# Kernel tuning notes

Hardware: AMD Instinct MI355X
Metric: run time of the kernel (lower is better)

## Reference

```python
"""Two layers of a hybrid diffusion / flow-matching backbone: one context pass and one denoising step sharing the same weights.

Each layer is a single adaLN-modulated mixer sub-layer with sandwich RMSNorm. One combined input projection is partitioned into three parallel head groups that all read the same normalised input:
  A) multi-scale pooling mixer: 4 channel groups, centred windows 2/4/8/16, mean minus self, per-group linear map, per-channel scale
  B) GQA softmax attention: per-head q/k RMSNorm, 2-D axial rotary on latent tokens only, 128-query blocks
  C) bidirectional gated DeltaNet: centred short conv on q/k/v, per-head decay, chunked delta rule, one scan per direction
Each branch output is multiplied by SiLU of its own gate slice. The gated branches are concatenated and sent through one output projection.
Context tokens are modulated by c_ctx and read only context tokens. Latent tokens are modulated by c. In the latent pass:
  - latent queries attend in one softmax to all latent keys plus all cached context keys;
  - each latent DeltaNet scan starts from its own direction's final context state.

Inputs:
  x_prompt     (BATCH, SEQ, D_MODEL)          context tokens of the new requests
  x_sample     (DEC_BATCH, DEC_SEQ, D_MODEL)  noisy latent tokens (grid rows = DEC_SEQ // GRID_W)
  cache_attn_k (DEC_BATCH, DEPTH, PAST_LEN, N_KV_HEADS, HEAD_DIM)  cached context keys (after k-RMSNorm, no position)
  cache_attn_v (DEC_BATCH, DEPTH, PAST_LEN, N_KV_HEADS, HEAD_DIM)  cached context values
  state_delta  (DEC_BATCH, DEPTH, 2, N_DELTA_HEADS, HEAD_DIM, HEAD_DIM)  final context DeltaNet states [fwd, bwd]
  c            (DEC_BATCH, D_MODEL)   conditioning vector of the denoising requests
  c_ctx        (D_MODEL,)             learned context modulation vector
  followed by the weights.

Outputs: the tuple (y_prompt, y_sample, new_attn_k, new_attn_v, new_state_delta) with
  y_prompt        (BATCH, SEQ, D_MODEL)
  y_sample        (DEC_BATCH, DEC_SEQ, D_MODEL)
  new_attn_k      (BATCH, DEPTH, SEQ, N_KV_HEADS, HEAD_DIM)
  new_attn_v      (BATCH, DEPTH, SEQ, N_KV_HEADS, HEAD_DIM)
  new_state_delta (BATCH, DEPTH, 2, N_DELTA_HEADS, HEAD_DIM, HEAD_DIM)
"""
import math
import jax, jax.numpy as jnp
from jax import lax
import numpy as np

D_MODEL = 1024
BATCH = 32
SEQ = 256
DEPTH = 2
DEC_BATCH = 4
DEC_SEQ = 4096
PAST_LEN = 256

GRID_W = 64
HEAD_DIM = 64
D_POOL = D_MODEL // 4
D_ATTN = D_MODEL // 2
D_DELTA = D_MODEL // 4
D_MIX = D_POOL + D_ATTN + D_DELTA
POOL_WINDOWS = (2, 4, 8, 16)
N_POOL_GROUPS = 4
POOL_GROUP_DIM = D_POOL // N_POOL_GROUPS
N_Q_HEADS = D_ATTN // HEAD_DIM
N_KV_HEADS = 2
Q_PER_KV = N_Q_HEADS // N_KV_HEADS
D_KV = N_KV_HEADS * HEAD_DIM
N_DELTA_HEADS = D_DELTA // HEAD_DIM
CONV_K = 4
CHUNK = 64
Q_BLOCK = 128
ROPE_THETA = 10000.0
EPS = 1e-6
IN_WIDTHS = (D_POOL, D_POOL, D_ATTN, D_KV, D_KV, D_ATTN, 3 * D_DELTA, 2 * N_DELTA_HEADS, 2 * N_DELTA_HEADS, D_DELTA)
D_IN = sum(IN_WIDTHS)


def rmsnorm(x, g):
    xf = x.astype(jnp.float32)
    y = xf * lax.rsqrt(jnp.mean(xf * xf, axis=-1, keepdims=True) + EPS)
    return (y * g.astype(jnp.float32)).astype(x.dtype)


def l2norm(x):
    xf = x.astype(jnp.float32)
    return xf * lax.rsqrt(jnp.sum(xf * xf, axis=-1, keepdims=True) + EPS)


def centred_mean_minus_self(u, w):
    L = u.shape[1]
    uf = u.astype(jnp.float32)
    cs = jnp.concatenate([jnp.zeros_like(uf[:, :1]), jnp.cumsum(uf, axis=1)], axis=1)
    t = jnp.arange(L)
    lo = jnp.clip(t - w // 2, 0, L)
    hi = jnp.clip(t - w // 2 + w, 0, L)
    cnt = (hi - lo).astype(jnp.float32)[None, :, None]
    return ((cs[:, hi] - cs[:, lo]) / cnt).astype(u.dtype) - u


def pool_mixer(u, pool_w, pool_scale):
    B, L, _ = u.shape
    ug = u.reshape(B, L, N_POOL_GROUPS, POOL_GROUP_DIM)
    pooled = jnp.stack([centred_mean_minus_self(ug[:, :, g], POOL_WINDOWS[g]) for g in range(N_POOL_GROUPS)], axis=2)
    out = jnp.einsum('blgc,gcd->blgd', pooled, pool_w).reshape(B, L, D_POOL)
    return out * pool_scale


def axial_rope(num_tokens):
    rows = num_tokens // GRID_W
    row = jnp.repeat(jnp.arange(rows, dtype=jnp.float32), GRID_W)
    col = (jnp.arange(rows * GRID_W) % GRID_W).astype(jnp.float32)
    axis_dim = HEAD_DIM // 2
    inv = ROPE_THETA ** (-jnp.arange(0, axis_dim, 2, dtype=jnp.float32) / axis_dim)
    ang = jnp.concatenate([row[:, None] * inv, col[:, None] * inv], axis=-1)
    return jnp.cos(ang), jnp.sin(ang)


def apply_rope(x, cos, sin):
    xf = x.astype(jnp.float32).reshape(x.shape[:-1] + (HEAD_DIM // 2, 2))
    x1, x2 = xf[..., 0], xf[..., 1]
    c = cos[None, :, None, :]
    s = sin[None, :, None, :]
    out = jnp.stack([x1 * c - x2 * s, x1 * s + x2 * c], axis=-1)
    return out.reshape(x.shape).astype(x.dtype)


def block_attention(q, k, v):
    B, Lq = q.shape[:2]
    nb = Lq // Q_BLOCK
    qb = q.reshape(B, nb, Q_BLOCK, N_KV_HEADS, Q_PER_KV, HEAD_DIM).transpose(1, 0, 2, 3, 4, 5)
    scale = HEAD_DIM ** -0.5

    def one_block(qblk):
        s = jnp.einsum('bqkgd,bskd->bkgqs', qblk, k, preferred_element_type=jnp.float32) * scale
        p = jax.nn.softmax(s, axis=-1).astype(v.dtype)
        return jnp.einsum('bkgqs,bskd->bqkgd', p, v)

    o = lax.map(one_block, qb)
    return o.transpose(1, 0, 2, 3, 4, 5).reshape(B, Lq, D_ATTN)


def centred_depthwise_conv(x, w):
    C = x.shape[-1]
    return lax.conv_general_dilated(
        x, w[:, None, :].astype(x.dtype), window_strides=(1,),
        padding=[(CONV_K // 2, CONV_K - 1 - CONV_K // 2)],
        dimension_numbers=('NWC', 'WIO', 'NWC'), feature_group_count=C)


def gated_delta_chunked(q, k, v, g, beta, s0):
    """Gated delta rule S_t = a_t S_{t-1}(I - b_t k_t k_t^T) + b_t k_t v_t^T, o_t = S_t^T q_t, in chunks.
    q, k: (B, L, H, DK) unit norm; v: (B, L, H, DV); g: (B, L, H) log decay; beta: (B, L, H); s0: (B, H, DK, DV)."""
    B, L, H, DK = q.shape
    DV = v.shape[-1]
    n = L // CHUNK
    f32 = jnp.float32

    def chunks(t):
        t = t.astype(f32).reshape((B, n, CHUNK, H) + t.shape[3:])
        return jnp.moveaxis(jnp.moveaxis(t, 1, 0), 3, 2)

    q = chunks(q) * DK ** -0.5
    k = chunks(k)
    v = chunks(v)
    g = chunks(g)
    beta = chunks(beta)
    gc = jnp.cumsum(g, axis=-1)
    idx = jnp.arange(CHUNK)
    incl = idx[:, None] >= idx[None, :]
    strict = idx[:, None] > idx[None, :]
    diff = gc[..., :, None] - gc[..., None, :]
    decay = jnp.where(incl, jnp.exp(jnp.where(incl, diff, 0.0)), 0.0)
    kb = k * beta[..., None]
    lower = jnp.where(strict, jnp.einsum('nbhid,nbhjd->nbhij', kb, k) * decay, 0.0)
    a = lower + jnp.eye(CHUNK, dtype=f32)
    u = lax.linalg.triangular_solve(a, v * beta[..., None], left_side=True, lower=True, unit_diagonal=True)
    w = lax.linalg.triangular_solve(a, kb * jnp.exp(gc)[..., None], left_side=True, lower=True, unit_diagonal=True)
    attn = jnp.einsum('nbhid,nbhjd->nbhij', q, k) * decay
    qg = q * jnp.exp(gc)[..., None]
    g_last = gc[..., -1]
    kdec = k * jnp.exp(g_last[..., None] - gc)[..., None]

    def step(S, inp):
        w_i, u_i, qg_i, a_i, kd_i, gl_i = inp
        v_new = u_i - jnp.einsum('bhck,bhkv->bhcv', w_i, S)
        o = jnp.einsum('bhck,bhkv->bhcv', qg_i, S) + jnp.einsum('bhij,bhjv->bhiv', a_i, v_new)
        S = S * jnp.exp(gl_i)[..., None, None] + jnp.einsum('bhck,bhcv->bhkv', kd_i, v_new)
        return S, o

    S, o = lax.scan(step, s0.astype(f32), (w, u, qg, attn, kdec, g_last))
    o = jnp.swapaxes(jnp.moveaxis(o, 0, 1), 2, 3).reshape(B, L, H, DV)
    return o, S


def trunk_layer(x, cond, w_mod, b_mod, norm_pre, norm_post, w_in, w_out, pool_w, pool_scale,
                q_norm, k_norm, conv_w, a_log, dt_bias, o_norm, ctx_k=None, ctx_v=None, ctx_state=None):
    B, L, _ = x.shape
    latent = ctx_k is not None
    mod = (jnp.dot(jax.nn.silu(cond), w_mod) + b_mod)[:, None, :]
    shift, scale, gate = jnp.split(mod, 3, axis=-1)
    h = rmsnorm(x, norm_pre) * (1 + scale) + shift
    z = jnp.einsum('bld,de->ble', h, w_in)
    points = np.cumsum(IN_WIDTHS)[:-1].tolist()
    u_pool, g_pool, q, k, v, g_attn, qkv_d, b_d, a_d, g_delta = jnp.split(z, points, axis=-1)

    o_pool = pool_mixer(u_pool, pool_w, pool_scale)

    q = rmsnorm(q.reshape(B, L, N_Q_HEADS, HEAD_DIM), q_norm)
    k = rmsnorm(k.reshape(B, L, N_KV_HEADS, HEAD_DIM), k_norm)
    v = v.reshape(B, L, N_KV_HEADS, HEAD_DIM)
    if latent:
        cos, sin = axial_rope(L)
        q_r = apply_rope(q, cos, sin)
        k_all = jnp.concatenate([apply_rope(k, cos, sin), ctx_k.astype(k.dtype)], axis=1)
        v_all = jnp.concatenate([v, ctx_v.astype(v.dtype)], axis=1)
    else:
        q_r, k_all, v_all = q, k, v
    o_attn = block_attention(q_r, k_all, v_all)

    qkv_d = jax.nn.silu(centred_depthwise_conv(qkv_d, conv_w))
    qd, kd, vd = jnp.split(qkv_d, 3, axis=-1)
    qd = l2norm(qd.reshape(B, L, N_DELTA_HEADS, HEAD_DIM))
    kd = l2norm(kd.reshape(B, L, N_DELTA_HEADS, HEAD_DIM))
    vd = vd.reshape(B, L, N_DELTA_HEADS, HEAD_DIM)
    beta = jax.nn.sigmoid(b_d.astype(jnp.float32)).reshape(B, L, 2, N_DELTA_HEADS)
    g = -jnp.exp(a_log.astype(jnp.float32)) * jax.nn.softplus(
        a_d.astype(jnp.float32).reshape(B, L, 2, N_DELTA_HEADS) + dt_bias.astype(jnp.float32))
    if latent:
        s0 = ctx_state
    else:
        s0 = jnp.zeros((B, 2, N_DELTA_HEADS, HEAD_DIM, HEAD_DIM), jnp.float32)
    o_f, s_f = gated_delta_chunked(qd, kd, vd, g[:, :, 0], beta[:, :, 0], s0[:, 0])
    o_b, s_b = gated_delta_chunked(jnp.flip(qd, 1), jnp.flip(kd, 1), jnp.flip(vd, 1),
                                   jnp.flip(g[:, :, 1], 1), jnp.flip(beta[:, :, 1], 1), s0[:, 1])
    o_delta = rmsnorm(o_f + jnp.flip(o_b, 1), o_norm).reshape(B, L, D_DELTA).astype(x.dtype)

    gates = jax.nn.silu(jnp.concatenate([g_pool, g_attn, g_delta], axis=-1))
    branches = jnp.concatenate([o_pool.astype(x.dtype), o_attn.astype(x.dtype), o_delta], axis=-1)
    y = jnp.einsum('ble,ed->bld', gates * branches, w_out)
    x = x + gate * rmsnorm(y, norm_post)
    if latent:
        return x
    return x, k, v, jnp.stack([s_f, s_b], axis=1).astype(x.dtype)


def setup_inputs(seed: int = 0) -> dict:
    key = jax.random.key(seed)
    ks = jax.random.split(key, 24)
    f32 = jnp.float32

    def nrm(k, shape, s):
        return jax.random.normal(k, shape, f32) * s

    x_prompt = nrm(ks[0], (BATCH, SEQ, D_MODEL), 1.0)
    x_sample = nrm(ks[1], (DEC_BATCH, DEC_SEQ, D_MODEL), 1.0)
    cache_attn_k = nrm(ks[2], (DEC_BATCH, DEPTH, PAST_LEN, N_KV_HEADS, HEAD_DIM), 1.0)
    cache_attn_v = nrm(ks[3], (DEC_BATCH, DEPTH, PAST_LEN, N_KV_HEADS, HEAD_DIM), 1.0)
    state_delta = nrm(ks[4], (DEC_BATCH, DEPTH, 2, N_DELTA_HEADS, HEAD_DIM, HEAD_DIM), HEAD_DIM ** -0.5)
    c = nrm(ks[5], (DEC_BATCH, D_MODEL), 1.0)
    c_ctx = nrm(ks[6], (D_MODEL,), 1.0)
    w_mod = nrm(ks[7], (DEPTH, D_MODEL, 3 * D_MODEL), 0.5 * D_MODEL ** -0.5)
    b_mod = nrm(ks[8], (DEPTH, 3 * D_MODEL), 0.01)
    norm_pre = 1.0 + nrm(ks[9], (DEPTH, D_MODEL), 0.02)
    norm_post = 1.0 + nrm(ks[10], (DEPTH, D_MODEL), 0.02)
    w_in = nrm(ks[11], (DEPTH, D_MODEL, D_IN), D_MODEL ** -0.5)
    w_out = nrm(ks[12], (DEPTH, D_MIX, D_MODEL), D_MIX ** -0.5)
    pool_w = nrm(ks[13], (DEPTH, N_POOL_GROUPS, POOL_GROUP_DIM, POOL_GROUP_DIM), POOL_GROUP_DIM ** -0.5)
    pool_scale = 1.0 + nrm(ks[14], (DEPTH, D_POOL), 0.02)
    q_norm = 1.0 + nrm(ks[15], (DEPTH, HEAD_DIM), 0.02)
    k_norm = 1.0 + nrm(ks[16], (DEPTH, HEAD_DIM), 0.02)
    conv_w = nrm(ks[17], (DEPTH, CONV_K, 3 * D_DELTA), CONV_K ** -0.5)
    a_log = jnp.log(jax.random.uniform(ks[18], (DEPTH, 2, N_DELTA_HEADS), f32, 1.0, 16.0))
    dt = jnp.exp(jax.random.uniform(ks[19], (DEPTH, 2, N_DELTA_HEADS), f32, math.log(1e-3), math.log(1e-1)))
    dt_bias = dt + jnp.log(-jnp.expm1(-dt))
    o_norm = 1.0 + nrm(ks[20], (DEPTH, HEAD_DIM), 0.02)
    return {"x_prompt": x_prompt, "x_sample": x_sample, "cache_attn_k": cache_attn_k,
            "cache_attn_v": cache_attn_v, "state_delta": state_delta, "c": c, "c_ctx": c_ctx,
            "w_mod": w_mod, "b_mod": b_mod, "norm_pre": norm_pre, "norm_post": norm_post,
            "w_in": w_in, "w_out": w_out, "pool_w": pool_w, "pool_scale": pool_scale,
            "q_norm": q_norm, "k_norm": k_norm, "conv_w": conv_w, "a_log": a_log,
            "dt_bias": dt_bias, "o_norm": o_norm}


def reference(x_prompt, x_sample, cache_attn_k, cache_attn_v, state_delta, c, c_ctx,
              w_mod, b_mod, norm_pre, norm_post, w_in, w_out, pool_w, pool_scale,
              q_norm, k_norm, conv_w, a_log, dt_bias, o_norm):
    ctx_cond = c_ctx[None, :]
    hp = x_prompt
    hs = x_sample
    new_k, new_v, new_s = [], [], []
    for l in range(DEPTH):
        lw = (w_mod[l], b_mod[l], norm_pre[l], norm_post[l], w_in[l], w_out[l], pool_w[l], pool_scale[l],
              q_norm[l], k_norm[l], conv_w[l], a_log[l], dt_bias[l], o_norm[l])
        hp, k_l, v_l, s_l = trunk_layer(hp, ctx_cond, *lw)
        hs = trunk_layer(hs, c, *lw, ctx_k=cache_attn_k[:, l], ctx_v=cache_attn_v[:, l],
                         ctx_state=state_delta[:, l])
        new_k.append(k_l)
        new_v.append(v_l)
        new_s.append(s_l)
    new_attn_k = jnp.stack(new_k, axis=1)
    new_attn_v = jnp.stack(new_v, axis=1)
    new_state_delta = jnp.stack(new_s, axis=1)
    return (hp, hs, new_attn_k, new_attn_v, new_state_delta)
```

## Files before the change

### kernel.hip

```cpp
#include <hip/hip_runtime.h>
#include <hip/hip_cooperative_groups.h>
#include <hip/hip_bf16.h>
#include <cstdio>
#include <cstdint>
#include <cmath>
namespace cg = cooperative_groups;
constexpr int NWAVES = 8;
constexpr int DMOD = 1024, NPR = 8192, NSM = 16384, NTOK = 24576, NIN = 3072;
constexpr float EPS = 1e-6f;
constexpr size_t MiB = 1u << 20;
constexpr size_t WS_CTL = 0, CTL_ZERO_BYTES = 64 * 1024;
constexpr size_t WS_WIN = 1 * MiB;
constexpr size_t WS_WOUT = 13 * MiB;
constexpr size_t WS_POOLW = 17 * MiB;
constexpr size_t WS_MOD = 17 * MiB + 128 * 1024;
constexpr size_t WS_ROPE = 17 * MiB + 256 * 1024;
constexpr size_t WS_BG = 18 * MiB;
constexpr size_t WS_SS = 18 * MiB + 1536 * 1024;
constexpr size_t WS_X2 = 21 * MiB;
constexpr size_t WS_Z = 69 * MiB;
constexpr size_t WS_R4 = 117 * MiB;
constexpr size_t WS_H = WS_R4, WS_DN = WS_R4;
constexpr size_t WS_Q = WS_R4 + 96 * MiB, WS_KP = WS_R4 + 120 * MiB, WS_VP = WS_R4 + 122 * MiB, WS_KS = WS_R4 + 124 * MiB, WS_VS = WS_R4 + 129 * MiB, WS_END = WS_R4 + 134 * MiB;
static_assert(WS_END <= 256 * MiB, "ws map");
constexpr int CW_BAR = 1024;
constexpr size_t OUT_Y = 0, OUT_K = 25165824, OUT_V = 27262976, OUT_S = 29360128;
constexpr int RING_BYTES = 152576;
constexpr int MISC_OFF = RING_BYTES, LDS_BYTES = RING_BYTES + 512;

namespace pg8 {
#define PG8_LAS __attribute__((address_space(3)))
typedef unsigned short bf16_t;
typedef short bf16x8 __attribute__((ext_vector_type(8)));
typedef float f32x4 __attribute__((ext_vector_type(4)));
typedef unsigned u32x4 __attribute__((ext_vector_type(4)));
constexpr int BM = 256, BK = 64, HALF = 128, HTB = HALF * BK * 2  , STAGE_BYTES = 8 * HTB, NXCD = 8, WGM = 8;

__host__ __device__ __forceinline__ int lds_byte(int r, int c) { const int st = (r >> 4) * 2 + (c >> 5), rr = r & 15, cc = c & 31, ob = rr * 64 + cc * 2; return st * 1024 + (ob ^ (((ob >> 9) & 1) << 5)); }
__host__ __device__ __forceinline__ void stage_rc(int b, int& R, int& C) { const int st = b / 1024, sb = b % 1024, swz = sb ^ (((sb >> 9) & 1) << 5); R = (st >> 1) * 16 + swz / 64; C = (st & 1) * 32 + (swz % 64) / 2; }
__host__ __device__ __forceinline__ int perm32(int rho) { const int n = rho >> 4, i = rho & 15; return 8 * (i >> 2) + 4 * n + (i & 3); }

struct Unit { int pm, pn; };
struct Gemm { const bf16_t* A; const bf16_t* Bt; int M, N, K; };

struct StaticOrder {
    int nM, nN, nwg, G, c;
    __host__ __device__ void init(int M, int N, int G_, int c_) { nM = M / BM; nN = N / BM; nwg = nM * nN; G = G_; c = c_; }
    __host__ __device__ bool next(int i, Unit& u) const {
        const long L = (long)i * G + c; if (L >= nwg) return false;
        int wgid = (int)L; { const int q = nwg / NXCD, r = nwg % NXCD, xcd = wgid % NXCD, off = wgid / NXCD; wgid = (xcd < r ? xcd * (q + 1) : r * (q + 1) + (xcd - r) * q) + off; }
        const int nig = WGM * nN, gid = wgid / nig, fm = gid * WGM, gsz = (nM - fm) < WGM ? (nM - fm) : WGM;
        u.pm = fm + ((wgid % nig) % gsz); u.pn = (wgid % nig) / gsz; return true;
    }
    __device__ __forceinline__ void a_ready(const Unit&) const {}
    __device__ __forceinline__ void done(const Unit&) const {}
};

struct PaOrder {
    int x, j, r0, nr;
    __device__ __forceinline__ bool next(int i, Unit& u) const {
        if (i >= nr) return false;
        const int p = (r0 + i) * 32 + j, ci = p / 12; u.pm = 12 * x + (p - 12 * ci); u.pn = ci < 5 ? ci + 2 : (ci < 7 ? ci - 5 : ci); return true; }
    __device__ __forceinline__ void a_ready(const Unit&) const {}
    __device__ __forceinline__ void done(const Unit&) const {}
};
struct OneSched {
    int pm, pn;
    __device__ __forceinline__ bool next(int i, Unit& u) const { if (i > 0) return false; u.pm = pm; u.pn = pn; return true; }
    __device__ __forceinline__ void a_ready(const Unit&) const {}
    __device__ __forceinline__ void done(const Unit&) const {}
};

__device__ __forceinline__ unsigned cvt_pk_bf16(float lo, float hi) { unsigned r; asm volatile("v_cvt_pk_bf16_f32 %0, %1, %2" : "=v"(r) : "v"(lo), "v"(hi)); return r; }
typedef float f32x2 __attribute__((ext_vector_type(2)));
__device__ __forceinline__ float silu_f(float x) { return x * __builtin_amdgcn_rcpf(1.0f + __builtin_amdgcn_exp2f(-1.4426950408889634f * x)); }
__device__ __forceinline__ float softplus_f(float x) { return fmaxf(x, 0.f) + log1pf(__expf(-fabsf(x))); }
__device__ __forceinline__ u32x4 pack8(const float (&v)[8]) { u32x4 w; w.x = cvt_pk_bf16(v[0], v[1]); w.y = cvt_pk_bf16(v[2], v[3]); w.z = cvt_pk_bf16(v[4], v[5]); w.w = cvt_pk_bf16(v[6], v[7]); return w; }
struct EpiIn {
    static constexpr bool PERM = true, AFTER_DRAIN = false;
    unsigned char* ws; float* outK; float* outV;
    const PG8_LAS float* tab;
    int nostore;
    __device__ __forceinline__ void operator()(const f32x4 (&acc)[2][2][4][2], const Unit& u, int wr, int wc, int fr_in, int fq_in) const {
        int fr = fr_in, fq = fq_in; asm volatile("" : "+v"(fr), "+v"(fq));
        const int pn = u.pn, pm = u.pm;
        const int rowb = pm * BM + wr * 64 + fr;
        if (pn == 0 || pn == 1 || (pn >= 5 && pn != 11)) {
            bf16_t* dst; int colb; bool act;
            if (pn == 0) { dst = (bf16_t*)(ws + WS_Z); colb = 0; act = false; }
            else if (pn >= 7 && pn <= 9) { dst = (bf16_t*)(ws + WS_Z); colb = 256 + (pn - 7) * 256; act = false; }
            else if (pn == 1) { dst = (bf16_t*)(ws + WS_X2); colb = 0; act = true; }
            else if (pn == 10) { dst = (bf16_t*)(ws + WS_X2); colb = 768; act = true; }
            else { dst = (bf16_t*)(ws + WS_X2); colb = 256 + (pn - 5) * 256; act = true; }
            colb += 64 * wc + 8 * fq;
#pragma unroll
            for (int ai = 0; ai < 2; ++ai)
#pragma unroll
                for (int m = 0; m < 4; ++m) { bf16_t* rowp = dst + (size_t)(rowb + ai * HALF + m * 16) * 1024 + colb;
#pragma unroll
                    for (int bj = 0; bj < 2; ++bj) { float v[8];
#pragma unroll
                        for (int e = 0; e < 8; ++e) { const float x = acc[ai][bj][m][e >> 2][e & 3]; v[e] = act ? silu_f(x) : x; }
                        if (!nostore) { *(u32x4*)(rowp + bj * 32) = pack8(v); } } }
        } else if (pn == 11) {
            if (wc == 0 && fq < 2) {
                float* BG = (float*)(ws + WS_BG);
                f32x4 na[2], db[2];
#pragma unroll
                for (int n = 0; n < 2; ++n) { const f32x4 a = *(const PG8_LAS f32x4*)(tab + 2176 + 4 * n); db[n] = *(const PG8_LAS f32x4*)(tab + 2184 + 4 * n);
#pragma unroll
                    for (int e = 0; e < 4; ++e) na[n][e] = -__builtin_amdgcn_exp2f(1.4426950408889634f * a[e]); }
#pragma unroll
                for (int ai = 0; ai < 2; ++ai)
#pragma unroll
                    for (int m = 0; m < 4; ++m) { const int row = rowb + ai * HALF + m * 16; float* bp = BG + (size_t)row * 16 + 8 * fq;
#pragma unroll
                        for (int n = 0; n < 2; ++n) { const f32x4 v = acc[ai][0][m][n]; f32x4 o;
#pragma unroll
                            for (int e = 0; e < 4; ++e) {
                                const float sg = __builtin_amdgcn_rcpf(1.0f + __builtin_amdgcn_exp2f(-1.4426950408889634f * v[e]));
                                const float x = v[e] + db[n][e];
                                const float sp = fmaxf(x, 0.f) + 0.6931471805599453f * __builtin_amdgcn_logf(1.0f + __builtin_amdgcn_exp2f(-1.4426950408889634f * fabsf(x)));
                                o[e] = fq == 0 ? sg : na[n][e] * sp; }
                            if (!nostore) { *(f32x4*)(bp + 4 * n) = o; } } }
            }
        } else {
            const bool isq = (pn != 4), isk = (pn == 4 && wc < 2), latent = (pm >= 32), nrm = isq || isk, roped = latent && nrm;
            const PG8_LAS float* nw = tab + (isq ? 2048 : 2112); const PG8_LAS float* rope = tab;
            const float osc = isq ? 0.125f * 1.4426950408889634f : 1.0f;
            const int kvh = wc & 1;
#pragma unroll
            for (int ai = 0; ai < 2; ++ai)
#pragma unroll
                for (int m = 0; m < 4; ++m) {
                    const int row = rowb + ai * HALF + m * 16;
                    float rinv = 1.0f;
                    if (nrm) { float ss = 0.f;
#pragma unroll
                        for (int bj = 0; bj < 2; ++bj)
#pragma unroll
                            for (int n = 0; n < 2; ++n) { const f32x4 x = acc[ai][bj][m][n]; ss += (x[0] * x[0] + x[1] * x[1]) + (x[2] * x[2] + x[3] * x[3]); }
                        ss += __shfl_xor(ss, 16); ss += __shfl_xor(ss, 32);
                        rinv = rsqrtf(ss * (1.0f / 64.0f) + 1e-6f) * osc; }
                    const int t = latent ? ((row - 8192) & 4095) : (row & 255);
#pragma unroll
                    for (int bj = 0; bj < 2; ++bj) {
                        float v[8];
#pragma unroll
                        for (int e = 0; e < 8; ++e) v[e] = acc[ai][bj][m][e >> 2][e & 3];
                        if (nrm) { const f32x4 g0 = *(const PG8_LAS f32x4*)(nw + 32 * bj + 8 * fq), g1 = *(const PG8_LAS f32x4*)(nw + 32 * bj + 8 * fq + 4);
#pragma unroll
                            for (int e = 0; e < 4; ++e) { v[e] = v[e] * rinv * g0[e]; v[4 + e] = v[4 + e] * rinv * g1[e]; } }
                        if (roped) { const int pos = bj ? (t & 63) : (t >> 6);
                            const f32x4 c4 = *(const PG8_LAS f32x4*)(rope + pos * 16 + 4 * fq), s4 = *(const PG8_LAS f32x4*)(rope + 1024 + pos * 16 + 4 * fq);
#pragma unroll
                            for (int p = 0; p < 4; ++p) { const float x1 = v[2 * p], x2 = v[2 * p + 1]; v[2 * p] = x1 * c4[p] - x2 * s4[p]; v[2 * p + 1] = x1 * s4[p] + x2 * c4[p]; } }
                        if (isq) {
                            if (!nostore) { *(u32x4*)((bf16_t*)(ws + WS_Q) + (size_t)row * 512 + ((pn - 2) * 4 + wc) * 64 + 8 * fq + bj * 32) = pack8(v); }
                        } else if (!latent) {
                            const int b = row >> 8;
                            float* op = (isk ? outK : outV) + (size_t)b * (2 * 256 * 128) + (size_t)t * 128 + kvh * 64 + 8 * fq + bj * 32;
                            if (!nostore) { *(f32x4*)op = (f32x4){v[0], v[1], v[2], v[3]}; *(f32x4*)(op + 4) = (f32x4){v[4], v[5], v[6], v[7]}; }
                            if (!nostore) { *(u32x4*)((bf16_t*)(ws + (isk ? WS_KP : WS_VP)) + (size_t)row * 128 + kvh * 64 + 8 * fq + bj * 32) = pack8(v); }
                        } else {
                            const int b = (row - 8192) >> 12;
                            if (!nostore) { *(u32x4*)((bf16_t*)(ws + (isk ? WS_KS : WS_VS)) + ((size_t)b * 4352 + t) * 128 + kvh * 64 + 8 * fq + bj * 32) = pack8(v); }
                        }
                    }
                }
        }
    }
};
struct EpiOut {
    static constexpr bool PERM = true, AFTER_DRAIN = false;
    bf16_t* Y; float* SS;
    __device__ __forceinline__ void operator()(const f32x4 (&acc)[2][2][4][2], const Unit& u, int wr, int wc, int fr_in, int fq_in) const {
        int fr = fr_in, fq = fq_in; asm volatile("" : "+v"(fr), "+v"(fq));
        const int rowb = u.pm * BM + wr * 64 + fr, colb = u.pn * BM + wc * 32 + 8 * fq;
#pragma unroll
        for (int ai = 0; ai < 2; ++ai)
#pragma unroll
            for (int m = 0; m < 4; ++m) { const int row = rowb + ai * HALF + m * 16; bf16_t* rowp = Y + (size_t)row * 1024 + colb; float ss = 0.f;
#pragma unroll
                for (int bj = 0; bj < 2; ++bj) { const f32x4 v0 = acc[ai][bj][m][0], v1 = acc[ai][bj][m][1];
                    ss += (v0[0] * v0[0] + v0[1] * v0[1]) + (v0[2] * v0[2] + v0[3] * v0[3]) + (v1[0] * v1[0] + v1[1] * v1[1]) + (v1[2] * v1[2] + v1[3] * v1[3]);
                    u32x4 w; w.x = cvt_pk_bf16(v0[0], v0[1]); w.y = cvt_pk_bf16(v0[2], v0[3]); w.z = cvt_pk_bf16(v1[0], v1[1]); w.w = cvt_pk_bf16(v1[2], v1[3]);
                    *(u32x4*)(rowp + bj * HALF) = w; }
                ss += __shfl_xor(ss, 16); ss += __shfl_xor(ss, 32);
                if (fq == 0) SS[(size_t)row * 16 + u.pn * 4 + wc] = ss; }
    }
};

struct EpiNull {
    static constexpr bool PERM = true, AFTER_DRAIN = false;
    float* sink;
    __device__ __forceinline__ void operator()(const f32x4 (&acc)[2][2][4][2], const Unit& u, int wr, int wc, int fr, int fq) const {
        float s = 0.f;
#pragma unroll
        for (int ai = 0; ai < 2; ++ai)
#pragma unroll
            for (int bj = 0; bj < 2; ++bj)
#pragma unroll
                for (int m = 0; m < 4; ++m)
#pragma unroll
                    for (int n = 0; n < 2; ++n) s += (acc[ai][bj][m][n][0] + acc[ai][bj][m][n][1]) + (acc[ai][bj][m][n][2] + acc[ai][bj][m][n][3]);
        if (s != s) sink[u.pm * 12 + u.pn] = s;
    }
};

template <class Epi, class Sched, bool ALIGN_EPI = false, bool SP2 = false>
__device__ __forceinline__ void gemm_phase(PG8_LAS unsigned char* lds, const Gemm g, const Sched& S, const Epi& E) {
    int tid_l = threadIdx.x; asm volatile("" : "+v"(tid_l));
    const int tid = tid_l, wid = __builtin_amdgcn_readfirstlane(tid >> 6), lane = tid & 63, wr = wid >> 2, wc = wid & 3, fr = lane & 15, fq = lane >> 4;
    const int K = g.K, nt = K / BK;
    unsigned voffA[2], voffB[2];
#pragma unroll
    for (int i = 0; i < 2; ++i) { int R, C; stage_rc(tid * 16 + i * 8192, R, C); const int Rb = Epi::PERM ? ((R & ~31) + perm32(R & 31)) : R;
        voffA[i] = (unsigned)(R * K + C) * 2u; voffB[i] = (unsigned)(Rb * K + C) * 2u; }
    const size_t kstep = (size_t)(BK * 2);
    const size_t hstep = (size_t)HALF * K * 2;
    const size_t tstep = 2 * hstep;
    const unsigned ldsw = (unsigned)wid * 1024u;
    const int aoff = lds_byte(wr * 64 + fr, fq * 8), boff = lds_byte(wc * 32 + fr, fq * 8);
#define PG8_SA(b, h) (((b) * 2 + (h)) * HTB)
#define PG8_SB(b, h) ((4 + (b) * 2 + (h)) * HTB)
#define PG8_STAGE(bufoff, gbase, voff) do { _Pragma("unroll") for (int _i = 0; _i < 2; ++_i) \
        __builtin_amdgcn_global_load_lds((const unsigned*)((const char*)(gbase) + (voff)[_i]), (PG8_LAS unsigned*)(lds + (bufoff) + ldsw + _i * 8192), 16, 0, 0); } while (0)
#define PG8_LDA(dst, b, h) do { _Pragma("unroll") for (int m = 0; m < 4; ++m) _Pragma("unroll") for (int k = 0; k < 2; ++k) dst[m][k] = *(const PG8_LAS bf16x8*)(lds + PG8_SA(b, h) + aoff + m * 2048 + k * 1024); } while (0)
#define PG8_LDB(dst, b, h) do { _Pragma("unroll") for (int n = 0; n < 2; ++n) _Pragma("unroll") for (int k = 0; k < 2; ++k) dst[n][k] = *(const PG8_LAS bf16x8*)(lds + PG8_SB(b, h) + boff + n * 2048 + k * 1024); } while (0)
#define PG8_MMA(ai, bj, At, Bt) do { __builtin_amdgcn_s_setprio(1); _Pragma("unroll") for (int m = 0; m < 4; ++m) _Pragma("unroll") for (int n = 0; n < 2; ++n) _Pragma("unroll") for (int k = 0; k < 2; ++k) \
        acc[ai][bj][m][n] = __builtin_amdgcn_mfma_f32_16x16x32_bf16(Bt[n][k], At[m][k], acc[ai][bj][m][n], 0, 0, 0); __builtin_amdgcn_s_setprio(0); } while (0)
#define PG8_WAIT_V(n) asm volatile("s_waitcnt vmcnt(" #n ")" ::: "memory")
#define PG8_WAIT_L(n) asm volatile("s_waitcnt lgkmcnt(" #n ")" ::: "memory")
#define PG8_BAR __builtin_amdgcn_s_barrier()
#define PG8_SCHED __builtin_amdgcn_sched_barrier(0)
    Unit cur, nxt; int ui = 0;
    if (!S.next(0, cur)) return;
    f32x4 acc[2][2][4][2];
#pragma unroll
    for (int a = 0; a < 2; ++a)
#pragma unroll
        for (int b = 0; b < 2; ++b)
#pragma unroll
            for (int m = 0; m < 4; ++m)
#pragma unroll
                for (int n = 0; n < 2; ++n) acc[a][b][m][n] = (f32x4){0.f, 0.f, 0.f, 0.f};
    bf16x8 At[4][2], B0[2][2], B1[2][2];
    const char* cA = (const char*)g.A + (size_t)cur.pm * tstep; const char* cB = (const char*)g.Bt + (size_t)cur.pn * tstep;
    S.a_ready(cur);
    if constexpr (SP2) {
        PG8_STAGE(PG8_SB(0, 0), cB, voffB); PG8_STAGE(PG8_SB(0, 1), cB + hstep, voffB); PG8_STAGE(PG8_SA(0, 0), cA, voffA); PG8_STAGE(PG8_SA(0, 1), cA + hstep, voffA);
        if (wr == 1) PG8_BAR;
        PG8_WAIT_V(2); PG8_BAR;
        PG8_STAGE(PG8_SB(1, 0), cB + kstep, voffB); PG8_STAGE(PG8_SA(1, 0), cA + kstep, voffA); PG8_STAGE(PG8_SB(1, 1), cB + hstep + kstep, voffB);
        PG8_WAIT_V(6); PG8_BAR;
    } else {
        PG8_STAGE(PG8_SB(0, 0), cB, voffB); PG8_STAGE(PG8_SA(0, 0), cA, voffA); PG8_STAGE(PG8_SB(0, 1), cB + hstep, voffB); PG8_STAGE(PG8_SA(0, 1), cA + hstep, voffA);
        if (wr == 1) PG8_BAR;
        PG8_WAIT_V(4); PG8_BAR;
        PG8_STAGE(PG8_SB(1, 0), cB + kstep, voffB); PG8_STAGE(PG8_SA(1, 0), cA + kstep, voffA); PG8_STAGE(PG8_SB(1, 1), cB + hstep + kstep, voffB);
        PG8_WAIT_V(6); PG8_BAR;
    }
    for (;;) {
        const bool has_next = S.next(ui + 1, nxt);
        const char* nA = has_next ? (const char*)g.A + (size_t)nxt.pm * tstep : cA; const char* nB = has_next ? (const char*)g.Bt + (size_t)nxt.pn * tstep : cB;
        for (int t = 0; t < nt; t += 2) {
            const bool last = (t == nt - 2);
            const char* a1 = cA + (size_t)(t + 1) * kstep;
            const char* a2 = last ? nA : cA + (size_t)(t + 2) * kstep; const char* b2 = last ? nB : cB + (size_t)(t + 2) * kstep;
            const char* a3 = a2 + kstep; const char* b3 = b2 + kstep;
            if (last && has_next) S.a_ready(nxt);
            if constexpr (SP2) {
            PG8_LDB(B0, 0, 0); PG8_LDB(B1, 0, 1); PG8_SCHED; PG8_LDA(At, 0, 0); PG8_STAGE(PG8_SA(1, 1), a1 + hstep, voffA);
            PG8_WAIT_V(8); PG8_WAIT_L(0); PG8_BAR; PG8_MMA(0, 0, At, B0); PG8_MMA(0, 1, At, B1); PG8_BAR; PG8_SCHED;
            PG8_LDA(At, 0, 1); PG8_STAGE(PG8_SB(0, 0), b2, voffB); PG8_STAGE(PG8_SB(0, 1), b2 + hstep, voffB); PG8_STAGE(PG8_SA(0, 0), a2, voffA);
            PG8_WAIT_V(8); PG8_WAIT_L(0); PG8_BAR; PG8_MMA(1, 0, At, B0); PG8_MMA(1, 1, At, B1); PG8_BAR; PG8_SCHED;
            PG8_LDB(B0, 1, 0); PG8_LDB(B1, 1, 1); PG8_SCHED; PG8_LDA(At, 1, 0); PG8_STAGE(PG8_SA(0, 1), a2 + hstep, voffA);
            PG8_WAIT_V(8); PG8_WAIT_L(0); PG8_BAR; PG8_MMA(0, 0, At, B0); PG8_MMA(0, 1, At, B1); PG8_BAR; PG8_SCHED;
            PG8_LDA(At, 1, 1); PG8_STAGE(PG8_SB(1, 0), b3, voffB); PG8_STAGE(PG8_SB(1, 1), b3 + hstep, voffB); PG8_STAGE(PG8_SA(1, 0), a3, voffA);
            PG8_WAIT_V(8); PG8_WAIT_L(0); PG8_BAR; PG8_MMA(1, 0, At, B0); PG8_MMA(1, 1, At, B1); PG8_BAR; PG8_SCHED;
            } else {
            PG8_LDB(B0, 0, 0); PG8_SCHED; PG8_LDA(At, 0, 0); PG8_STAGE(PG8_SA(1, 1), a1 + hstep, voffA);
            PG8_WAIT_L(8); PG8_BAR; PG8_WAIT_L(0); PG8_MMA(0, 0, At, B0); PG8_BAR; PG8_SCHED;
            PG8_LDB(B1, 0, 1); PG8_STAGE(PG8_SB(0, 0), b2, voffB);
            PG8_BAR; PG8_WAIT_L(0); PG8_MMA(0, 1, At, B1); PG8_BAR;
            PG8_LDA(At, 0, 1); PG8_STAGE(PG8_SA(0, 0), a2, voffA);
            PG8_BAR; PG8_WAIT_L(0); PG8_MMA(1, 0, At, B0); PG8_BAR; PG8_SCHED;
            PG8_STAGE(PG8_SB(0, 1), b2 + hstep, voffB);
            PG8_WAIT_V(6); PG8_BAR; PG8_MMA(1, 1, At, B1); PG8_BAR;
            PG8_LDB(B0, 1, 0); PG8_SCHED; PG8_LDA(At, 1, 0); PG8_STAGE(PG8_SA(0, 1), a2 + hstep, voffA);
            PG8_WAIT_L(8); PG8_BAR; PG8_WAIT_L(0); PG8_MMA(0, 0, At, B0); PG8_BAR; PG8_SCHED;
            PG8_LDB(B1, 1, 1); PG8_STAGE(PG8_SB(1, 0), b3, voffB);
            PG8_BAR; PG8_WAIT_L(0); PG8_MMA(0, 1, At, B1); PG8_BAR;
            PG8_LDA(At, 1, 1); PG8_STAGE(PG8_SA(1, 0), a3, voffA);
            PG8_BAR; PG8_WAIT_L(0); PG8_MMA(1, 0, At, B0); PG8_BAR; PG8_SCHED;
            PG8_STAGE(PG8_SB(1, 1), b3 + hstep, voffB);
            PG8_WAIT_V(6); PG8_BAR; PG8_MMA(1, 1, At, B1); PG8_BAR;
            }
        }
        if constexpr (ALIGN_EPI) { if (wr == 0) PG8_BAR; }
        if constexpr (!Epi::AFTER_DRAIN) { E(acc, cur, wr, wc, fr, fq); S.done(cur); }
        if (!has_next) break;
#pragma unroll
        for (int a = 0; a < 2; ++a)
#pragma unroll
            for (int b = 0; b < 2; ++b)
#pragma unroll
                for (int m = 0; m < 4; ++m)
#pragma unroll
                    for (int n = 0; n < 2; ++n) acc[a][b][m][n] = (f32x4){0.f, 0.f, 0.f, 0.f};
        cur = nxt; cA = nA; cB = nB; ++ui;
        if constexpr (ALIGN_EPI) { if (wr == 1) PG8_BAR; }
    }
    PG8_WAIT_V(0);
    if constexpr (!ALIGN_EPI) { if (wr == 0) PG8_BAR; }
    PG8_BAR;
    if constexpr (Epi::AFTER_DRAIN) { E.fused(acc, cur, wr, wc, fr, fq, lds, wid, lane); S.done(cur); }
#undef PG8_SA
#undef PG8_SB
#undef PG8_STAGE
#undef PG8_LDA
#undef PG8_LDB
#undef PG8_MMA
#undef PG8_WAIT_V
#undef PG8_WAIT_L
#undef PG8_BAR
#undef PG8_SCHED
}
}

namespace attn_body {
using bf16=__hip_bfloat16;
using bf16x8=__attribute__((ext_vector_type(8)))short;
using s16x4=__attribute__((ext_vector_type(4)))short;
using f32x16=__attribute__((ext_vector_type(16)))float;
using u32x4=__attribute__((ext_vector_type(4)))unsigned;
constexpr int D=64;
constexpr int NW=8,QBLK=32,QB=QBLK*NW,KVBLK=64;
constexpr int ATTN_UNIT_ROWS=QB;
__device__ __forceinline__ int crow(int r,int hi){return (r&3)+8*(r>>2)+4*hi;}
#define SBAR() __builtin_amdgcn_sched_barrier(0)
constexpr int NSLOT=3, SLOTB=8192;
constexpr int LDS_K=0, LDS_V=NSLOT*SLOTB, LDS_WS=2*NSLOT*SLOTB, LDS_OST=LDS_WS+NW*64*4, LDS_BYTES=LDS_OST+NW*4096;
constexpr float C2=0.125f*1.4426950408889634f;
__device__ __forceinline__ void glds16(const void*gsrc,unsigned lds_dst){unsigned keep;
  asm volatile("s_mov_b32 %0, m0\n\ts_mov_b32 m0, %2\n\ts_nop 0\n\tglobal_load_lds_dwordx4 %1, off\n\ts_mov_b32 m0, %0":"=&s"(keep):"v"(gsrc),"s"(lds_dst):"memory");}
__device__ __forceinline__ float max3f(float a,float b,float c){float r;asm("v_max3_f32 %0, %1, %2, %3":"=v"(r):"v"(a),"v"(b),"v"(c));return r;}
__device__ __forceinline__ float max2f(float a,float b){float r;asm("v_max_f32_e32 %0, %1, %2":"=v"(r):"v"(a),"v"(b));return r;}
__device__ __forceinline__ float fadd_s(float a,float b){float r;asm("v_add_f32_e32 %0, %1, %2":"=v"(r):"v"(a),"v"(b));return r;}
__device__ __forceinline__ float fsub_s(float a,float b){float r;asm("v_sub_f32_e32 %0, %1, %2":"=v"(r):"v"(a),"v"(b));return r;}
typedef float f32x2_t __attribute__((ext_vector_type(2))); typedef __bf16 bf16x2_t __attribute__((ext_vector_type(2)));
__device__ __forceinline__ unsigned cvtpk_s(float lo,float hi){f32x2_t v={lo,hi};bf16x2_t b=__builtin_convertvector(v,bf16x2_t);return __builtin_bit_cast(unsigned,b);}
#define WAIT_BAR(N) asm volatile("s_waitcnt vmcnt(" #N ") lgkmcnt(0)\n\ts_barrier":::"memory")

__device__ __forceinline__ void qkt(f32x16&p0,f32x16&p1,const char*Kslot,const bf16x8*qr,const f32x16&negm,int r32,int hi){
  const int kb0=r32*128+(((r32&7)^hi)<<4);
  #pragma unroll
  for(int d0=0;d0<4;++d0){
    const bf16x8 b0=*reinterpret_cast<const bf16x8*>(Kslot+(kb0^(d0<<5)));
    const bf16x8 b1=*reinterpret_cast<const bf16x8*>(Kslot+(kb0^(d0<<5))+4096);
    if(d0==0){p0=__builtin_amdgcn_mfma_f32_32x32x16_bf16(b0,qr[0],negm,0,0,0);p1=__builtin_amdgcn_mfma_f32_32x32x16_bf16(b1,qr[0],negm,0,0,0);}
    else{p0=__builtin_amdgcn_mfma_f32_32x32x16_bf16(b0,qr[d0],p0,0,0,0);p1=__builtin_amdgcn_mfma_f32_32x32x16_bf16(b1,qr[d0],p1,0,0,0);}}
}
typedef __attribute__((address_space(3))) const char* lds_cptr;
typedef short v4i16_t __attribute__((ext_vector_type(4)));
typedef __attribute__((address_space(3))) const bf16x8* lds_k8;
__device__ __forceinline__ void kload2(bf16x8*kf,lds_cptr kslot,unsigned koff,int j){ const lds_cptr p=kslot+(koff^(unsigned)(j<<5)); kf[2*j]=*(lds_k8)p; kf[2*j+1]=*(lds_k8)(p+4096); }
__device__ __forceinline__ void kload8(bf16x8*kf,lds_cptr kslot,unsigned koff){ kload2(kf,kslot,koff,0); kload2(kf,kslot,koff,1); kload2(kf,kslot,koff,2); kload2(kf,kslot,koff,3); }
__device__ __forceinline__ s16x4 vtr(lds_cptr p){ return __builtin_bit_cast(s16x4,__builtin_amdgcn_ds_read_tr16_b64_v4i16((__attribute__((address_space(3))) v4i16_t*)p)); }
__device__ __forceinline__ float rowmax(const f32x16&p0,const f32x16&p1){
  float a=max3f(p0[0],p0[1],p1[0]),b=max3f(p0[2],p0[3],p1[1]);a=max3f(a,p1[2],p1[3]);
  #pragma unroll
  for(int r=4;r<16;r+=4){a=max3f(a,p0[r],p0[r+1]);b=max3f(b,p0[r+2],p0[r+3]);a=max3f(a,p1[r],p1[r+1]);b=max3f(b,p1[r+2],p1[r+3]);}
  const float m=max2f(a,b);
  auto rr=__builtin_amdgcn_permlane32_swap(__float_as_uint(m),__float_as_uint(m),false,false);
  return max2f(__uint_as_float(rr[0]),__uint_as_float(rr[1]));
}
__device__ __forceinline__ void pv(f32x16*o,int vb,bf16x8 pa0,bf16x8 pa1,bf16x8 pa2,bf16x8 pa3){
  #pragma unroll
  for(int d0=0;d0<2;++d0){s16x4 lo[4],hi[4];
    #pragma unroll
    for(int ks=0;ks<4;++ks){
      asm volatile("ds_read_b64_tr_b16 %0,%1 offset:%c2":"=&v"(lo[ks]):"v"(vb),"i"(d0*4096+ks*1024):"memory");
      asm volatile("ds_read_b64_tr_b16 %0,%1 offset:%c2":"=&v"(hi[ks]):"v"(vb),"i"(d0*4096+ks*1024+512):"memory");}
    asm volatile("s_waitcnt lgkmcnt(0)":::"memory");SBAR();
    #define PK(k) (bf16x8){lo[k][0],lo[k][1],lo[k][2],lo[k][3],hi[k][0],hi[k][1],hi[k][2],hi[k][3]}
    o[d0]=__builtin_amdgcn_mfma_f32_32x32x16_bf16(pa0,PK(0),o[d0],0,0,0);
    o[d0]=__builtin_amdgcn_mfma_f32_32x32x16_bf16(pa1,PK(1),o[d0],0,0,0);
    o[d0]=__builtin_amdgcn_mfma_f32_32x32x16_bf16(pa2,PK(2),o[d0],0,0,0);
    o[d0]=__builtin_amdgcn_mfma_f32_32x32x16_bf16(pa3,PK(3),o[d0],0,0,0);
    #undef PK
  }
}

#ifndef ATTN_STORE16
#define ATTN_STORE16(p,v) (*(u32x4*)(p)=(v))
#endif
template<int THRL> __device__ __forceinline__ void attn_unit(const bf16*Qu,int QP,const bf16*__restrict__ Kh,const bf16*__restrict__ Vh,int KVP,bf16*Ou,int OP,int NT,char*shm,bool dry=false){
  int tid_l=threadIdx.x; asm volatile("":"+v"(tid_l)); const int tid=tid_l,lane=tid&63,r32=lane&31,hi=lane>>5; const int wid=__builtin_amdgcn_readfirstlane(tid>>6);
  const bf16*Qw=Qu+(long)(wid*QBLK)*QP;
  const unsigned lds0=(unsigned)(uintptr_t)shm;
  float*wsf=(float*)(shm+LDS_WS)+wid*64;
  const bf16*ksrc=Kh+(long)(8*wid+(lane>>3))*KVP+(((lane&7)^((lane>>3)&7))*8);
  const bf16*vsrc=Vh+(long)(16*(wid&3)+(lane>>2))*KVP+(wid>>2)*32+(lane&3)*8;
  const unsigned kdst=lds0+LDS_K+wid*1024, vdst=lds0+LDS_V+wid*1024;
  #define DMA_K(t,slot) glds16(ksrc+(long)(t)*KVBLK*KVP,(unsigned)__builtin_amdgcn_readfirstlane(kdst+(slot)))
  #define DMA_V(t,slot) glds16(vsrc+(long)(t)*KVBLK*KVP,(unsigned)__builtin_amdgcn_readfirstlane(vdst+(slot)))
  const int vb0=(int)(lds0+LDS_V)+((lane>>4)&1)*32+(lane&3)*8+(4*hi+((lane&15)>>2))*64;
  const char*Kbase=shm+LDS_K; bf16x8 kf[8];
  const lds_cptr shm3=(lds_cptr)shm; const lds_cptr kp0=shm3+LDS_K; const unsigned koff=(unsigned)(r32*128+(((r32&7)^hi)<<4)); const lds_cptr vp0=shm3+LDS_V+((lane>>4)&1)*32+(lane&3)*8+(4*hi+((lane&15)>>2))*64;
  DMA_K(0,0);DMA_V(0,0);DMA_K(1,SLOTB);
  bf16x8 qr[4];
  #pragma unroll
  for(int d0=0;d0<4;++d0)qr[d0]=*reinterpret_cast<const bf16x8*>(&Qw[(long)r32*QP+d0*16+hi*8]);
  float mhat=0.f,l_reg=0.f;f32x16 o[2];o[0]=f32x16{};o[1]=f32x16{};f32x16 negm=f32x16{};asm volatile("":"+v"(negm));
  #define CMASK(P0,P1,t) do{}while(0)
  bool resc=false;
  #define START(P0,P1) do{ const float rm=rowmax(P0,P1); resc=false; \
    { const float dl=rm; mhat=fadd_s(mhat,dl); \
      _Pragma("unroll") for(int r=0;r<16;++r){P0[r]=fsub_s(P0[r],dl);P1[r]=fsub_s(P1[r],dl);} \
      _Pragma("unroll") for(int r=0;r<16;++r)negm[r]=-mhat; asm volatile("":"+v"(negm)); } \
    _Pragma("unroll") for(int r=0;r<16;++r)P0[r]=__builtin_amdgcn_exp2f(P0[r]); }while(0)
  #define RESC() do{ if(resc){ asm volatile("s_waitcnt lgkmcnt(0)":::"memory"); \
      _Pragma("unroll") for(int d_=0;d_<2;++d_) _Pragma("unroll") for(int r=0;r<16;++r)o[d_][r]*=wsf[crow(r,hi)]; } }while(0)
  f32x16 pA0,pA1,pB0,pB1;
  int sl_prev=0,sl_cur=0,sl_next=SLOTB;
  #define ROT() do{sl_prev=sl_cur;sl_cur=sl_next;sl_next=(sl_next==(NSLOT-1)*SLOTB)?0:sl_next+SLOTB;}while(0)
  DMA_K(2,2*SLOTB);
  WAIT_BAR(3);
  qkt(pA0,pA1,Kbase,qr,negm,r32,hi);asm volatile("s_nop 15\n\ts_nop 7":"+v"(pA0),"+v"(pA1));CMASK(pA0,pA1,0);
  START(pA0,pA1);
  _Pragma("unroll") for(int r=0;r<16;++r)pA1[r]=__builtin_amdgcn_exp2f(pA1[r]);
  WAIT_BAR(0);
  DMA_K(3,0);DMA_V(1,SLOTB);
  ROT();
  kload8(kf,kp0+sl_cur,koff);
  WAIT_BAR(2);
  s16x4 vlo[8],vhi[8]; u32x4 pw0,pw1,pw2,pw3;
  #define PKW(P,B) cvtpk_s(P[B],P[B+1])
  #define PAF(k) __builtin_bit_cast(bf16x8,pw##k)
  #define VFR(i) (bf16x8){vlo[i][0],vlo[i][1],vlo[i][2],vlo[i][3],vhi[i][0],vhi[i][1],vhi[i][2],vhi[i][3]}
  #define PIN(x) asm volatile("":"+v"(x))
  #define MX3(a,b,c) __builtin_fmaxf(__builtin_fmaxf((a),(b)),(c))
  #define GAPA(MF,A0,A1,A2,A3,W0,W1,PW) do{ MF; sacc+=A0; sacc+=A1; sacc+=A2; sacc+=A3; PIN(sacc); W0; W1; PIN(PW); SBAR(); }while(0)
  #define EX(v) __builtin_amdgcn_exp2f(v)
  #define GAPB(MF,X,B) do{ MF; X[B]=EX(X[B]); X[B+1]=EX(X[B+1]); X[B+2]=EX(X[B+2]); X[B+3]=EX(X[B+3]); PIN(X); SBAR(); }while(0)
  #define VRD(i) do{ vlo[i]=vtr(vp_+(((i)>>2)*4096+((i)&3)*1024)); vhi[i]=vtr(vp_+(((i)>>2)*4096+((i)&3)*1024+512)); }while(0)
  #define KRD(G,j) do{ if(G){ kload2(kf,kp0+sl_next,koff,j); SBAR(); } }while(0)
  #define STEP(C0,C1,P0,P1,t,GK,GV,GL) do{ SBAR(); \
    const lds_cptr vp_=vp0+sl_prev; \
    VRD(0); SBAR(); float sacc=(P0[0]+P0[1]); \
    GAPA(C0=__builtin_amdgcn_mfma_f32_32x32x16_bf16(kf[0],qr[0],negm,0,0,0), P0[2],P0[3],P0[4],P0[5],     pw0[0]=PKW(P0,0), pw0[1]=PKW(P0,2), pw0); \
    VRD(4); SBAR(); GAPA(C1=__builtin_amdgcn_mfma_f32_32x32x16_bf16(kf[1],qr[0],negm,0,0,0), P0[6],P0[7],P0[8],P0[9],     pw0[2]=PKW(P0,4), pw0[3]=PKW(P0,6), pw0); \
    VRD(1); SBAR(); GAPA(C0=__builtin_amdgcn_mfma_f32_32x32x16_bf16(kf[2],qr[1],C0,0,0,0),   P0[10],P0[11],P0[12],P0[13], pw1[0]=PKW(P0,8), pw1[1]=PKW(P0,10), pw1); \
    VRD(5); SBAR(); GAPA(C1=__builtin_amdgcn_mfma_f32_32x32x16_bf16(kf[3],qr[1],C1,0,0,0),   P0[14],P0[15],P1[0],P1[1],   pw1[2]=PKW(P0,12),pw1[3]=PKW(P0,14), pw1); \
    VRD(2); SBAR(); GAPA(C0=__builtin_amdgcn_mfma_f32_32x32x16_bf16(kf[4],qr[2],C0,0,0,0),   P1[2],P1[3],P1[4],P1[5],     pw2[0]=PKW(P1,0), pw2[1]=PKW(P1,2), pw2); \
    VRD(6); SBAR(); GAPA(C1=__builtin_amdgcn_mfma_f32_32x32x16_bf16(kf[5],qr[2],C1,0,0,0),   P1[6],P1[7],P1[8],P1[9],     pw2[2]=PKW(P1,4), pw2[3]=PKW(P1,6), pw2); \
    VRD(3); SBAR(); GAPA(C0=__builtin_amdgcn_mfma_f32_32x32x16_bf16(kf[6],qr[3],C0,0,0,0),   P1[10],P1[11],P1[12],P1[13], pw3[0]=PKW(P1,8), pw3[1]=PKW(P1,10), pw3); \
    VRD(7); SBAR(); GAPA(C1=__builtin_amdgcn_mfma_f32_32x32x16_bf16(kf[7],qr[3],C1,0,0,0),   P1[14],P1[15],0.f,0.f,       pw3[2]=PKW(P1,12),pw3[3]=PKW(P1,14), pw3); \
    l_reg+=sacc; \
    if(GK){DMA_K((t)+3,sl_cur);} if(GV){DMA_V((t)+1,sl_next);} \
    CMASK(C0,C1,t); \
    { float a=MX3(C0[0],C0[1],C1[0]),b=MX3(C0[2],C0[3],C1[1]); a=MX3(a,C1[2],C1[3]); \
      _Pragma("unroll") for(int r=4;r<16;r+=4){a=MX3(a,C0[r],C0[r+1]);b=MX3(b,C0[r+2],C0[r+3]);a=MX3(a,C1[r],C1[r+1]);b=MX3(b,C1[r+2],C1[r+3]);} \
      float rm=__builtin_fmaxf(a,b); { auto rr=__builtin_amdgcn_permlane32_swap(__float_as_uint(rm),__float_as_uint(rm),false,false); rm=__builtin_fmaxf(__uint_as_float(rr[0]),__uint_as_float(rr[1])); } \
      resc=false; \
      if(__builtin_expect(__any(rm>(float)THRL),0)){ const float dl=__builtin_fmaxf(rm,0.f); mhat+=dl; \
        _Pragma("unroll") for(int r=0;r<16;++r){C0[r]-=dl;C1[r]-=dl;} \
        _Pragma("unroll") for(int r=0;r<16;++r)negm[r]=-mhat; asm volatile("":"+v"(negm)); \
        const float f=__builtin_amdgcn_exp2f(-dl); l_reg*=f; if(hi==0)wsf[r32]=f; resc=true; } } \
    SBAR(); \
    GAPB(o[0]=__builtin_amdgcn_mfma_f32_32x32x16_bf16(PAF(0),VFR(0),o[0],0,0,0), C0,0); \
    GAPB(o[1]=__builtin_amdgcn_mfma_f32_32x32x16_bf16(PAF(0),VFR(4),o[1],0,0,0), C0,4); \
    KRD(GL,0); GAPB(o[0]=__builtin_amdgcn_mfma_f32_32x32x16_bf16(PAF(1),VFR(1),o[0],0,0,0), C0,8); \
    KRD(GL,1); GAPB(o[1]=__builtin_amdgcn_mfma_f32_32x32x16_bf16(PAF(1),VFR(5),o[1],0,0,0), C0,12); \
    KRD(GL,2); GAPB(o[0]=__builtin_amdgcn_mfma_f32_32x32x16_bf16(PAF(2),VFR(2),o[0],0,0,0), C1,0); \
    KRD(GL,3); GAPB(o[1]=__builtin_amdgcn_mfma_f32_32x32x16_bf16(PAF(2),VFR(6),o[1],0,0,0), C1,4); \
    GAPB(o[0]=__builtin_amdgcn_mfma_f32_32x32x16_bf16(PAF(3),VFR(3),o[0],0,0,0), C1,8); \
    GAPB(o[1]=__builtin_amdgcn_mfma_f32_32x32x16_bf16(PAF(3),VFR(7),o[1],0,0,0), C1,12); \
    }while(0)
  int t=1;
  for(;t+5<NT;t+=2){
    STEP(pB0,pB1,pA0,pA1,t,true,true,true);     WAIT_BAR(2); RESC(); ROT();
    STEP(pA0,pA1,pB0,pB1,t+1,true,true,true);   WAIT_BAR(2); RESC(); ROT();
  }
  #define ENDW(tt) do{ if((tt)+3<NT){WAIT_BAR(2);} else if((tt)+2<NT){WAIT_BAR(1);} else {WAIT_BAR(0);} }while(0)
  for(;t+1<NT;t+=2){
    STEP(pB0,pB1,pA0,pA1,t,(t+3<NT),(t+1<NT),(t+1<NT));       ENDW(t);   RESC(); ROT();
    STEP(pA0,pA1,pB0,pB1,t+1,(t+4<NT),(t+2<NT),(t+2<NT));     ENDW(t+1); RESC(); ROT();
  }
  STEP(pB0,pB1,pA0,pA1,NT-1,false,false,false); RESC();
  { float sacc=pB0[0]+pB0[1]; _Pragma("unroll") for(int r=2;r<16;++r)sacc+=pB0[r]; _Pragma("unroll") for(int r=0;r<16;++r)sacc+=pB1[r]; l_reg+=sacc;
    pw0=(u32x4){PKW(pB0,0),PKW(pB0,2),PKW(pB0,4),PKW(pB0,6)};pw1=(u32x4){PKW(pB0,8),PKW(pB0,10),PKW(pB0,12),PKW(pB0,14)};pw2=(u32x4){PKW(pB1,0),PKW(pB1,2),PKW(pB1,4),PKW(pB1,6)};pw3=(u32x4){PKW(pB1,8),PKW(pB1,10),PKW(pB1,12),PKW(pB1,14)};
    SBAR(); pv(o,vb0+sl_cur,PAF(0),PAF(1),PAF(2),PAF(3)); }
  #undef PKW
  #undef PAF
  #undef VFR
  #undef PIN
  #undef MX3
  #undef GAPA
  #undef GAPB
  #undef EX
  #undef VRD
  #undef KRD
  #undef STEP
  #undef ENDW
  {auto rr=__builtin_amdgcn_permlane32_swap(__float_as_uint(l_reg),__float_as_uint(l_reg),false,false);l_reg=__uint_as_float(rr[0])+__uint_as_float(rr[1]);}
  if(hi==0)wsf[32+r32]=l_reg;asm volatile("s_waitcnt lgkmcnt(0)":::"memory");
  float rli[16];
  #pragma unroll
  for(int r=0;r<16;++r)rli[r]=__builtin_amdgcn_rcpf(wsf[32+crow(r,hi)]);
  bf16*Ow=Ou+(long)(wid*QBLK)*OP;
  { bf16*stg=(bf16*)(shm+LDS_OST)+wid*2048;
    #pragma unroll
    for(int r=0;r<16;++r){const int orow=crow(r,hi);
      #pragma unroll
      for(int d0=0;d0<2;++d0)stg[orow*64+d0*32+r32]=__float2bfloat16(o[d0][r]*rli[r]);}
    asm volatile("s_waitcnt lgkmcnt(0)":::"memory");
    #pragma unroll
    for(int i=0;i<4;++i){const int row=i*8+(lane>>3),ch=lane&7; const u32x4 v=*(const u32x4*)(stg+row*64+ch*8); const u32x4 g=*(const u32x4*)(Ow+(long)row*OP+ch*8); u32x4 w;
      #pragma unroll
      for(int e=0;e<4;++e){const float lo=__uint_as_float(v[e]<<16)*__uint_as_float(g[e]<<16),hh=__uint_as_float(v[e]&0xffff0000u)*__uint_as_float(g[e]&0xffff0000u); w[e]=cvtpk_s(lo,hh);}
      ATTN_STORE16(Ow+(long)row*OP+ch*8,dry?g:w);} }
  asm volatile("s_waitcnt lgkmcnt(0)\n\ts_barrier":::"memory");
  #undef DMA_K
  #undef DMA_V
  #undef CMASK
  #undef START
  #undef RESC
  #undef ROT
}
constexpr int ATTN_LDS_BYTES=LDS_BYTES;
#undef SBAR
#undef WAIT_BAR
}

#define GAS __attribute__((address_space(1)))
#define LAS __attribute__((address_space(3)))
typedef unsigned short bf16;
typedef unsigned v4u __attribute__((ext_vector_type(4)));
typedef unsigned v2u __attribute__((ext_vector_type(2)));
typedef float f32x4 __attribute__((ext_vector_type(4)));
typedef short bf16x8 __attribute__((ext_vector_type(8)));
typedef GAS unsigned gu32;
#define RLX_AGENT __ATOMIC_RELAXED, __HIP_MEMORY_SCOPE_AGENT
#define LDS_WAIT() asm volatile("s_waitcnt lgkmcnt(0)" ::: "memory")
typedef float f32x2_t __attribute__((ext_vector_type(2))); typedef __bf16 bf16x2_t __attribute__((ext_vector_type(2)));
__device__ __forceinline__ unsigned pk2(float lo, float hi) { f32x2_t v = {lo, hi}; return __builtin_bit_cast(unsigned, __builtin_convertvector(v, bf16x2_t)); }
__device__ __forceinline__ unsigned f2bf(float f) { return pk2(f, 0.f) & 0xffffu; }
__device__ __forceinline__ float bflo(unsigned u) { return __uint_as_float(u << 16); }
__device__ __forceinline__ float bfhi(unsigned u) { return __uint_as_float(u & 0xffff0000u); }
__device__ __forceinline__ float bf1(bf16 u) { return __uint_as_float((unsigned)u << 16); }

#define XB_TMO      128
#define XB_XCNT(j)  (256  + 64 * (j))
#define XB_XSUB(j)  (1280 + 64 * (j))
#define XB_XGEN(j)  (2304 + 64 * (j))
#define XB_TOP      3328
#define XB_TOPGEN   3392
#define XCD_BAR_WORDS 3456
#define XB_SPIN_CAP (1u << 20)
__device__ __forceinline__ unsigned xb_ld(unsigned* p)              { return __hip_atomic_load(p, __ATOMIC_RELAXED, __HIP_MEMORY_SCOPE_AGENT); }
__device__ __forceinline__ unsigned xb_add(unsigned* p, unsigned v) { return __hip_atomic_fetch_add(p, v, __ATOMIC_RELAXED, __HIP_MEMORY_SCOPE_AGENT); }
__device__ __forceinline__ unsigned xb_xcc_id() { return (unsigned)__builtin_amdgcn_s_getreg((3 << 11) | 20) & 0xFu; }
#define XB_SPIN(cond, bar) do { unsigned _sp = 0; while (cond) { __builtin_amdgcn_s_sleep(1); \
    if ((++_sp & 255u) == 0u) { if (xb_ld(&(bar)[XB_TMO])) break; if (_sp > XB_SPIN_CAP) { atomicAdd(&(bar)[XB_TMO], 1u); break; } } } } while (0)
struct XcdBarrier { unsigned* bar; unsigned x; volatile LAS unsigned* st; };
__device__ __forceinline__ XcdBarrier xcd_barrier_post(unsigned* bar, volatile LAS unsigned* st) {
    XcdBarrier b; b.bar = bar; b.x = xb_xcc_id(); b.st = st;
    if (threadIdx.x == 0) (void)xb_add(&bar[XB_XCNT(b.x)], 1u);
    return b;
}
__device__ __forceinline__ void xcd_barrier_complete(unsigned* bar, unsigned x, unsigned& nloc, unsigned& nx) {
    const unsigned G = gridDim.x * gridDim.y * gridDim.z;
    unsigned sum, cnt, mine, sp = 0u;
    for (;;) {
        sum = 0u; cnt = 0u; mine = 0u;
#pragma unroll
        for (unsigned j = 0; j < 16; ++j) { const unsigned c = xb_ld(&bar[XB_XCNT(j)]); sum += c; cnt += (c > 0u) ? 1u : 0u; mine = (j == x) ? c : mine; }
        if (sum == G) break;
        __builtin_amdgcn_s_sleep(1);
        if ((++sp & 255u) == 0u) { if (xb_ld(&bar[XB_TMO])) break; if (sp > XB_SPIN_CAP) { atomicAdd(&bar[XB_TMO], 1u); break; } }
    }
    nloc = mine > 0u ? mine : 1u; nx = cnt > 0u ? cnt : 1u;
}
__device__ __forceinline__ void xcd_barrier(const XcdBarrier& b) {
    asm volatile("s_waitcnt vmcnt(0)" ::: "memory");
    __syncthreads();
    if (threadIdx.x == 0) {
        unsigned* bar = b.bar; unsigned bx = b.x; asm volatile("" : "+s"(bx));
        __builtin_amdgcn_s_waitcnt(0);
        unsigned nloc = b.st[0], nx = b.st[1];
        if (nloc == 0u) { xcd_barrier_complete(bar, bx, nloc, nx); b.st[0] = nloc; b.st[1] = nx; }
        const unsigned old = xb_add(&bar[XB_XSUB(bx)], 1u);
        const unsigned gen = old / nloc;
        if (old + 1u == (gen + 1u) * nloc) {
            __builtin_amdgcn_fence(__ATOMIC_RELEASE, "agent");
            asm volatile("s_waitcnt vmcnt(0)" ::: "memory");
            const unsigned og = xb_add(&bar[XB_TOP], 1u);
            const unsigned tg = og / nx;
            if (og + 1u == (tg + 1u) * nx) xb_add(&bar[XB_TOPGEN], 1u);
            else XB_SPIN(xb_ld(&bar[XB_TOPGEN]) == tg, bar);
            __builtin_amdgcn_fence(__ATOMIC_ACQUIRE, "agent");
            xb_add(&bar[XB_XGEN(bx)], 1u);
            asm volatile("s_waitcnt vmcnt(0)" ::: "memory");
        } else {
            XB_SPIN(xb_ld(&bar[XB_XGEN(bx)]) == gen, bar);
            __builtin_amdgcn_fence(__ATOMIC_ACQUIRE, "agent");
            asm volatile("s_waitcnt vmcnt(0)" ::: "memory");
        }
    }
    __syncthreads();
}

#define XB_S_CNT(k, j) (4096 + 1024 * (k) + 64 * (j))
#define XB_S_TOP(k)    (4096 + 1024 * (k) + 992)
__device__ __forceinline__ void xcd_arrive(const XcdBarrier& b, int k) {
    asm volatile("s_waitcnt vmcnt(0)" ::: "memory");
    __syncthreads();
    if (threadIdx.x == 0) {
        unsigned* bar = b.bar; const unsigned nloc = b.st[0]; unsigned bx = b.x; asm volatile("" : "+s"(bx));
        const unsigned old = xb_add(&bar[XB_S_CNT(k, bx)], 1u);
        if (old + 1u == nloc) {
            __builtin_amdgcn_fence(__ATOMIC_RELEASE, "agent");
            asm volatile("s_waitcnt vmcnt(0)" ::: "memory");
            xb_add(&bar[XB_S_TOP(k)], 1u);
        }
    }
}
__device__ __forceinline__ void xcd_wait(const XcdBarrier& b, int k) {
    if (threadIdx.x == 0) {
        unsigned* bar = b.bar; const unsigned nx = b.st[1];
        XB_SPIN(xb_ld(&bar[XB_S_TOP(k)]) != nx, bar);
        __builtin_amdgcn_fence(__ATOMIC_ACQUIRE, "agent");
        asm volatile("s_waitcnt vmcnt(0)" ::: "memory");
    }
    __syncthreads();
}

struct Args { const float* in[21]; float* out; unsigned char* ws; };

__device__ __forceinline__ float wave_sum(float v) {
    v += __int_as_float(__builtin_amdgcn_update_dpp(0, __float_as_int(v), 0xB1, 0xF, 0xF, true));
    v += __int_as_float(__builtin_amdgcn_update_dpp(0, __float_as_int(v), 0x4E, 0xF, 0xF, true));
    v += __int_as_float(__builtin_amdgcn_update_dpp(0, __float_as_int(v), 0x141, 0xF, 0xF, true));
    v += __int_as_float(__builtin_amdgcn_update_dpp(0, __float_as_int(v), 0x140, 0xF, 0xF, true));
    const int b = __float_as_int(v);
    return (__int_as_float(__builtin_amdgcn_readlane(b, 0)) + __int_as_float(__builtin_amdgcn_readlane(b, 16))) + (__int_as_float(__builtin_amdgcn_readlane(b, 32)) + __int_as_float(__builtin_amdgcn_readlane(b, 48)));
}
__device__ __forceinline__ float fsilu(float x) { return x * __builtin_amdgcn_rcpf(1.0f + __builtin_amdgcn_exp2f(-1.4426950408889634f * x)); }
__device__ __forceinline__ f32x4 mfma16(bf16x8 a, bf16x8 b, f32x4 c) { return __builtin_amdgcn_mfma_f32_16x16x32_bf16(a, b, c, 0, 0, 0); }

__device__ __forceinline__ void* ldptr(volatile LAS unsigned* M, int w) {
    unsigned base = (unsigned)(uintptr_t)M; asm volatile("" : "+v"(base));
    volatile LAS unsigned* p = (volatile LAS unsigned*)(uintptr_t)base;
    const unsigned lo = __builtin_amdgcn_readfirstlane(p[w]), hi = __builtin_amdgcn_readfirstlane(p[w + 1]); return (void*)(GAS void*)(((unsigned long long)hi << 32) | (unsigned long long)lo); }
__device__ __forceinline__ void p0_transpose_item(const float* W, int Nsrc, int nsrc0, bf16* WT, int K, int drow0, LAS float* scr, int k0, int lane) {
    float x[32];
#pragma unroll
    for (int i = 0; i < 32; ++i) { const int kk = 2 * i + (lane >> 5); x[i] = W[(size_t)(k0 + kk) * Nsrc + nsrc0 + (lane & 31)]; }
#pragma unroll
    for (int i = 0; i < 32; ++i) { const int kk = 2 * i + (lane >> 5); scr[kk * 33 + (lane & 31)] = x[i]; }
    LDS_WAIT(); asm volatile("" ::: "memory");
    const int c = lane & 7;
#pragma unroll
    for (int j = 0; j < 4; ++j) { const int n = (lane >> 3) + 8 * j; const LAS float* s = scr + (8 * c) * 33 + n;
        v4u o; o.x = pk2(s[0 * 33], s[1 * 33]); o.y = pk2(s[2 * 33], s[3 * 33]); o.z = pk2(s[4 * 33], s[5 * 33]); o.w = pk2(s[6 * 33], s[7 * 33]);
        *(GAS v4u*)(WT + (size_t)(drow0 + n) * K + k0 + 8 * c) = o; }
    LDS_WAIT(); asm volatile("" ::: "memory");
}

#define INP(i) ((const float*)ldptr(MISC, 32 + 2 * (i)))
#define OUTP ((float*)ldptr(MISC, 32 + 42))
#define WSP ((unsigned char*)ldptr(MISC, 32 + 44))
template <int PD_R> __device__ __forceinline__ void pd_rows(volatile LAS unsigned* MISC, const int l, const int rbeg, const int rend, const int wrank, const int nwr, const int lane) {
    unsigned char* ws = WSP; float* out = OUTP; const float* x_prompt = INP(0); const float* x_sample = INP(1); const float* norm_pre = INP(9); const float* norm_post = INP(10);
    const float* modv = (const float*)(ws + WS_MOD); const float* SS = (const float*)(ws + WS_SS); const bf16* Yb = (const bf16*)(ws + WS_Z); bf16* Hb = (bf16*)(ws + WS_H);
    for (int row0 = rbeg + PD_R * wrank; row0 < rend; row0 += PD_R * nwr) {
        const int ci = row0 < NPR ? 0 : 1 + ((row0 - NPR) >> 12);
        const float* src = (l == 2) ? out + (size_t)row0 * DMOD : (row0 < NPR ? x_prompt + (size_t)row0 * DMOD : x_sample + (size_t)(row0 - NPR) * DMOD);
        f32x4 v[PD_R][4];
#pragma unroll
        for (int r = 0; r < PD_R; ++r)
#pragma unroll
            for (int j = 0; j < 4; ++j) v[r][j] = __builtin_nontemporal_load((const f32x4*)(src + (size_t)r * DMOD + 4 * lane + 256 * j));
        if (l > 0) {
            v2u yy[PD_R][4]; float ssp[PD_R];
#pragma unroll
            for (int r = 0; r < PD_R; ++r) { ssp[r] = lane < 16 ? SS[(size_t)(row0 + r) * 16 + lane] : 0.f;
#pragma unroll
                for (int j = 0; j < 4; ++j) yy[r][j] = __builtin_nontemporal_load((const v2u*)(Yb + (size_t)(row0 + r) * 1024 + 4 * lane + 256 * j)); }
            const float* gp = modv + (size_t)((l - 1) * 5 + ci) * 3072 + 2048; const float* np = norm_post + (l - 1) * 1024;
            asm volatile("" : "+s"(np));
            float rinv[PD_R];
#pragma unroll
            for (int r = 0; r < PD_R; ++r) rinv[r] = __int_as_float(__builtin_amdgcn_readfirstlane(__float_as_int(rsqrtf(wave_sum(ssp[r]) * (1.0f / 1024.0f) + EPS))));
#pragma unroll
            for (int j = 0; j < 4; ++j) { const int col = 4 * lane + 256 * j; const f32x4 g4 = *(const f32x4*)(gp + col), n4 = *(const f32x4*)(np + col);
#pragma unroll
                for (int r = 0; r < PD_R; ++r) { const v2u y2 = yy[r][j];
                    v[r][j][0] += g4[0] * (bflo(y2.x) * rinv[r] * n4[0]); v[r][j][1] += g4[1] * (bfhi(y2.x) * rinv[r] * n4[1]);
                    v[r][j][2] += g4[2] * (bflo(y2.y) * rinv[r] * n4[2]); v[r][j][3] += g4[3] * (bfhi(y2.y) * rinv[r] * n4[3]);
                    __builtin_nontemporal_store(v[r][j], (f32x4*)(out + (size_t)(row0 + r) * DMOD + col)); } }
        }
        if (l < 2) {
            float rinv2[PD_R];
#pragma unroll
            for (int r = 0; r < PD_R; ++r) { float s2 = 0.f;
#pragma unroll
                for (int j = 0; j < 4; ++j) s2 += (v[r][j][0] * v[r][j][0] + v[r][j][1] * v[r][j][1]) + (v[r][j][2] * v[r][j][2] + v[r][j][3] * v[r][j][3]);
                rinv2[r] = __int_as_float(__builtin_amdgcn_readfirstlane(__float_as_int(rsqrtf(wave_sum(s2) * (1.0f / 1024.0f) + EPS)))); }
            const float* mp = modv + (size_t)(l * 5 + ci) * 3072; const float* np = norm_pre + l * 1024;
            asm volatile("" : "+s"(np));
#pragma unroll
            for (int j = 0; j < 4; ++j) { const int col = 4 * lane + 256 * j;
                const f32x4 sh = *(const f32x4*)(mp + col), scl = *(const f32x4*)(mp + 1024 + col), n4 = *(const f32x4*)(np + col);
#pragma unroll
                for (int r = 0; r < PD_R; ++r) { f32x4 h;
#pragma unroll
                    for (int e = 0; e < 4; ++e) h[e] = v[r][j][e] * rinv2[r] * n4[e] * (1.0f + scl[e]) + sh[e];
                    v2u o; o.x = pk2(h[0], h[1]); o.y = pk2(h[2], h[3]);
                    *(v2u*)(Hb + (size_t)(row0 + r) * 1024 + col) = o; } }
        }
    }
}

__device__ __forceinline__ void ctx_rows(volatile LAS unsigned* MISC, const int l, const int gt, const int NGT) {
    unsigned char* ws = WSP; const float* cache_k = INP(2); const float* cache_v = INP(3); bf16* KSb = (bf16*)(ws + WS_KS); bf16* VSb = (bf16*)(ws + WS_VS);
    for (int idx = gt; idx < 2 * 32768; idx += NGT) { const int kv = idx >> 15, r = idx & 32767, b = r >> 13, j = (r >> 5) & 255, c4 = (r & 31) * 4;
        const float* sp = (kv ? cache_v : cache_k) + ((size_t)((b * 2 + l) * 256 + j)) * 128 + c4;
        const f32x4 x = *(const f32x4*)sp; v2u o; o.x = pk2(x[0], x[1]); o.y = pk2(x[2], x[3]);
        *(v2u*)((kv ? VSb : KSb) + ((size_t)b * 4352 + 4096 + j) * 128 + c4) = o; }
}

constexpr int DN_TS = 144;
constexpr int DN_TKN = 0, DN_TQN = 9216, DN_TKT = 18432, DN_TVN = 27648, DN_DIRB = 36864, DN_DIRSZ = 57600;
constexpr int DN_LF = 0, DN_WT = 17408, DN_WDT = 26624, DN_UT = 35840, DN_UDT = 45056, DN_SC = 54272, DN_TI = 55552;
static_assert(DN_DIRB + 2 * DN_DIRSZ <= RING_BYTES, "DeltaNet LDS map");
typedef short s16x4 __attribute__((ext_vector_type(4)));
__device__ __forceinline__ f32x4 mfma16k16(s16x4 a, s16x4 b, f32x4 c) { return __builtin_amdgcn_mfma_f32_16x16x16bf16_1k(a, b, c, 0, 0, 0); }
#define DN_LAUNDER(x_) asm volatile("" : "+v"(x_))
template <int DIR> __device__ __forceinline__ void dn_inv16(LAS unsigned char* db, int lane) {
    const int b = lane >> 4, c = lane & 15; float t[16];
    unsigned lb = (unsigned)(uintptr_t)(db + DN_LF) + (DIR == 0 ? (16 * b) * 276 : (48 - 16 * b) * 276); DN_LAUNDER(lb);
#pragma unroll
    for (int r = 0; r < 16; ++r) { float s = (r == c) ? 1.f : 0.f;
#pragma unroll
        for (int q = 0; q < 4; ++q) if (4 * q < r) { f32x4 Lr;
            if (DIR == 0) Lr = *(const LAS f32x4*)(uintptr_t)(lb + r * 272 + q * 16);
            else { const f32x4 y = *(const LAS f32x4*)(uintptr_t)(lb + (15 - r) * 272 + (12 - 4 * q) * 4); Lr = (f32x4){y[3], y[2], y[1], y[0]}; }
#pragma unroll
            for (int e = 0; e < 4; ++e) if (4 * q + e < r) s -= Lr[e] * t[4 * q + e]; }
        t[r] = s; }
    unsigned tb = (unsigned)(uintptr_t)(db + DN_TI) + b * 512 + c * 2; DN_LAUNDER(tb);
#pragma unroll
    for (int r = 0; r < 16; ++r) *(LAS bf16*)(uintptr_t)(tb + r * 32) = (bf16)f2bf(t[r]);
}
template <int DIR> __device__ __forceinline__ void dn_subst(LAS unsigned char* lds, LAS unsigned char* db, int gwv, int lane) {
    const int fr = lane & 15, fq = lane >> 4; const bool isw = gwv >= 2;
    s16x4 ti[4], al[6];
    unsigned tb = (unsigned)(uintptr_t)(db + DN_TI) + fr * 32 + fq * 8; DN_LAUNDER(tb);
#pragma unroll
    for (int bi = 0; bi < 4; ++bi) ti[bi] = *(const LAS s16x4*)(uintptr_t)(tb + bi * 512);
    unsigned lb = (unsigned)(uintptr_t)(db + DN_LF) + (DIR == 0 ? fr * 272 + fq * 16 : (15 - fr) * 272 + (12 - 4 * fq) * 4); DN_LAUNDER(lb);
#pragma unroll
    for (int bi = 1; bi < 4; ++bi)
#pragma unroll
        for (int bj = 0; bj < 3; ++bj) if (bj < bi) { f32x4 x;
            if (DIR == 0) x = *(const LAS f32x4*)(uintptr_t)(lb + (16 * bi) * 272 + (16 * bj) * 4);
            else { const f32x4 y = *(const LAS f32x4*)(uintptr_t)(lb + (48 - 16 * bi) * 272 + (48 - 16 * bj) * 4); x = (f32x4){y[3], y[2], y[1], y[0]}; }
            v2u pk; pk.x = pk2(-x[0], -x[1]); pk.y = pk2(-x[2], -x[3]); al[bi * (bi - 1) / 2 + bj] = __builtin_bit_cast(s16x4, pk); }
    unsigned sb = (unsigned)(uintptr_t)(db + DN_SC) + (DIR == 0 ? 4 * fq : 12 - 4 * fq) * 4; DN_LAUNDER(sb);
    const int cc0 = 32 * (gwv & 1) + fr;
    unsigned xb = (unsigned)(uintptr_t)(lds + (isw ? DN_TKN : DN_TVN)) + cc0 * 2 + (DIR == 0 ? 4 * fq : 12 - 4 * fq) * DN_TS; DN_LAUNDER(xb);
    unsigned rb = (unsigned)(uintptr_t)(db + (isw ? DN_WT : DN_UT)) + cc0 * DN_TS + (DIR == 0 ? 4 * fq : 12 - 4 * fq) * 2; DN_LAUNDER(rb);
#pragma unroll
    for (int tt = 0; tt < 2; ++tt) {
        f32x4 S[4], ed[4];
#pragma unroll
        for (int bi = 0; bi < 4; ++bi) { const int po = (DIR == 0 ? 16 * bi : 48 - 16 * bi);
            f32x4 be = *(const LAS f32x4*)(uintptr_t)(sb + po * 4), eg = *(const LAS f32x4*)(uintptr_t)(sb + 512 + po * 4), dd = *(const LAS f32x4*)(uintptr_t)(sb + 768 + po * 4);
            f32x4 xv;
#pragma unroll
            for (int e = 0; e < 4; ++e) xv[e] = bf1(*(const LAS bf16*)(uintptr_t)(xb + tt * 32 + (po + e) * DN_TS));
            f32x4 sv;
#pragma unroll
            for (int e = 0; e < 4; ++e) sv[e] = be[e] * (isw ? eg[e] * xv[e] : xv[e]);
            if (DIR == 0) { S[bi] = sv; ed[bi] = dd; } else { S[bi] = (f32x4){sv[3], sv[2], sv[1], sv[0]}; ed[bi] = (f32x4){dd[3], dd[2], dd[1], dd[0]}; } }
#define DN_CVT(v_) __builtin_bit_cast(s16x4, (v2u){pk2((v_)[0], (v_)[1]), pk2((v_)[2], (v_)[3])})
        const f32x4 zz = (f32x4){0.f, 0.f, 0.f, 0.f}; f32x4 X[4]; s16x4 xb0, xb1, xb2;
        X[0] = mfma16k16(ti[0], DN_CVT(S[0]), zz); xb0 = DN_CVT(X[0]);
        S[1] = mfma16k16(al[0], xb0, S[1]); X[1] = mfma16k16(ti[1], DN_CVT(S[1]), zz); xb1 = DN_CVT(X[1]);
        S[2] = mfma16k16(al[1], xb0, S[2]); S[2] = mfma16k16(al[2], xb1, S[2]); X[2] = mfma16k16(ti[2], DN_CVT(S[2]), zz); xb2 = DN_CVT(X[2]);
        S[3] = mfma16k16(al[3], xb0, S[3]); S[3] = mfma16k16(al[4], xb1, S[3]); S[3] = mfma16k16(al[5], xb2, S[3]); X[3] = mfma16k16(ti[3], DN_CVT(S[3]), zz);
#undef DN_CVT
#pragma unroll
        for (int bi = 0; bi < 4; ++bi) { const f32x4 x = X[bi]; const f32x4 xd = x * ed[bi]; const int po = (DIR == 0 ? 16 * bi : 48 - 16 * bi); v2u o, od;
            if (DIR == 0) { o.x = pk2(x[0], x[1]); o.y = pk2(x[2], x[3]); od.x = pk2(xd[0], xd[1]); od.y = pk2(xd[2], xd[3]); }
            else { o.x = pk2(x[3], x[2]); o.y = pk2(x[1], x[0]); od.x = pk2(xd[3], xd[2]); od.y = pk2(xd[1], xd[0]); }
            *(LAS v2u*)(uintptr_t)(rb + tt * 16 * DN_TS + po * 2) = o; *(LAS v2u*)(uintptr_t)(rb + 9216 + tt * 16 * DN_TS + po * 2) = od; }
    }
}

__device__ __forceinline__ void pa_thin_unit(volatile LAS unsigned* MISC, LAS unsigned char* lds, const int l, const int pm, const int wave, const int lane) {
    unsigned char* ws = WSP; const unsigned char* Hb = ws + WS_H; const unsigned char* Wt = ws + WS_WIN + ((size_t)l * NIN + 2816) * 2048; float* BG = (float*)(ws + WS_BG);
    const float* a_log = INP(18) + l * 8; const float* dt_bias = INP(19) + l * 8;
    const int fr = lane & 15, fq = lane >> 4;
    const int row0 = pm * 256 + wave * 32;
    LAS unsigned char* WL = lds;
    LAS unsigned char* XL = lds + 33024 + wave * 8704;
    { v4u wv[4];
#pragma unroll
      for (int q = 0; q < 4; ++q) wv[q] = *(const v4u*)(Wt + (size_t)(2 * wave + (q >> 1)) * 2048 + (q & 1) * 1024 + lane * 16);
#pragma unroll
      for (int q = 0; q < 4; ++q) *(LAS v4u*)(WL + (2 * wave + (q >> 1)) * 2064 + (q & 1) * 1024 + lane * 16) = wv[q]; }
    const unsigned char* xg = Hb + (size_t)(row0 + (lane >> 4)) * 2048 + (lane & 15) * 16;
    LAS unsigned char* xs = XL + (lane >> 4) * 272 + (lane & 15) * 16;
    v4u xa[8], xb[8];
#define TH_LOAD(dst_, kb_) do { _Pragma("unroll") for (int q_ = 0; q_ < 8; ++q_) dst_[q_] = *(const v4u*)(xg + (size_t)q_ * 4 * 2048 + (kb_) * 256); } while (0)
#define TH_PUT(src_) do { _Pragma("unroll") for (int q_ = 0; q_ < 8; ++q_) *(LAS v4u*)(xs + q_ * 4 * 272) = src_[q_]; } while (0)
#define TH_MMA(kb_) do { _Pragma("unroll") for (int s_ = 0; s_ < 4; ++s_) { const bf16x8 wf_ = *(const LAS bf16x8*)(WL + fr * 2064 + ((kb_) * 4 + s_) * 64 + fq * 16); \
        const bf16x8 x0_ = *(const LAS bf16x8*)(XL + fr * 272 + s_ * 64 + fq * 16), x1_ = *(const LAS bf16x8*)(XL + (16 + fr) * 272 + s_ * 64 + fq * 16); \
        acc[0] = mfma16(wf_, x0_, acc[0]); acc[1] = mfma16(wf_, x1_, acc[1]); } } while (0)
    f32x4 acc[2]; acc[0] = (f32x4){0.f, 0.f, 0.f, 0.f}; acc[1] = acc[0];
    TH_LOAD(xa, 0);
    __syncthreads();
#pragma unroll
    for (int kb = 0; kb < 8; kb += 2) {
        TH_PUT(xa); TH_LOAD(xb, kb + 1); TH_MMA(kb);
        TH_PUT(xb); if (kb + 2 < 8) TH_LOAD(xa, kb + 2); TH_MMA(kb + 1);
    }
#undef TH_LOAD
#undef TH_PUT
#undef TH_MMA
    f32x4 na, db;
    { const int jb = (fq & 1) * 4; const f32x4 a = *(const f32x4*)(a_log + jb); db = *(const f32x4*)(dt_bias + jb);
#pragma unroll
      for (int e = 0; e < 4; ++e) na[e] = -__builtin_amdgcn_exp2f(1.4426950408889634f * a[e]); }
#pragma unroll
    for (int t = 0; t < 2; ++t) { f32x4 o;
#pragma unroll
        for (int e = 0; e < 4; ++e) { const float v = acc[t][e];
            const float sg = __builtin_amdgcn_rcpf(1.0f + __builtin_amdgcn_exp2f(-1.4426950408889634f * v));
            const float xx = v + db[e];
            const float sp = fmaxf(xx, 0.f) + 0.6931471805599453f * __builtin_amdgcn_logf(1.0f + __builtin_amdgcn_exp2f(-1.4426950408889634f * fabsf(xx)));
            o[e] = fq < 2 ? sg : na[e] * sp; }
        *(f32x4*)(BG + (size_t)(row0 + 16 * t + fr) * 16 + 4 * fq) = o; }
}

__global__ void __launch_bounds__(NWAVES * 64, 2) mk_fwd(Args args) {
    extern __shared__ __attribute__((aligned(16))) unsigned char lds_raw[];
    LAS unsigned char* lds = (LAS unsigned char*)lds_raw;
    volatile LAS unsigned* MISC = (volatile LAS unsigned*)(lds + MISC_OFF);
    const int tid0 = threadIdx.x;
    const int G = gridDim.x, bid = blockIdx.x;
    const int vcu0 = (G % 8 == 0) ? (bid % 8) * (G / 8) + bid / 8 : bid;
#define PHASE_LOCALS() int tid = tid0, vcu = vcu0; asm volatile("" : "+v"(tid), "+s"(vcu)); \
    const int lane = tid & 63, wave = __builtin_amdgcn_readfirstlane(tid >> 6), fr = lane & 15, fq = lane >> 4, gw = vcu * NWAVES + wave, NGW = G * NWAVES; \
    (void)fr; (void)fq; (void)gw; (void)NGW; (void)lane; (void)wave
    for (int u = tid0; u < (LDS_BYTES - MISC_OFF) / 4; u += NWAVES * 64) ((LAS unsigned*)(lds + MISC_OFF))[u] = 0u;
    __syncthreads();
    if (tid0 < 46) ((LAS unsigned*)(lds + MISC_OFF))[32 + tid0] = ((const unsigned*)&args)[tid0];
    __syncthreads();
    XcdBarrier bar = xcd_barrier_post((unsigned*)(WSP + WS_CTL) + CW_BAR, MISC + 8);
    cg::grid_group grid = cg::this_grid();

#ifndef SKIP_P0
    asm volatile("; MARK_P0" ::: "memory");
    { PHASE_LOCALS();
    {
        unsigned char* ws = WSP; const float* w_in = INP(11); const float* w_out = INP(12); const float* pool_w = INP(13);
        bf16* Wt_in = (bf16*)(ws + WS_WIN); bf16* Wt_out = (bf16*)(ws + WS_WOUT); bf16* poolT = (bf16*)(ws + WS_POOLW); float* modv = (float*)(ws + WS_MOD); float* rope = (float*)(ws + WS_ROPE);
        const int gt = vcu * (NWAVES * 64) + tid, NGT = G * NWAVES * 64;
        for (int idx = gt; idx < 2 * 4 * 64 * 64; idx += NGT) { const int lg = idx >> 12, d = (idx >> 6) & 63, c = idx & 63; poolT[idx] = (bf16)f2bf(pool_w[(size_t)lg * 4096 + c * 64 + d]); }
        if (bid == G - 1) {
            for (int idx = tid; idx < 1024; idx += NWAVES * 64) { const int pos = idx >> 4, i = idx & 15;
                const float inv = exp2f(-(float)(2 * i) * (1.0f / 32.0f) * 13.287712379549449f); const float ang = (float)pos * inv;
                rope[idx] = cosf(ang); rope[1024 + idx] = sinf(ang); }
        }
        __syncthreads();
        const float* cvec = INP(5); const float* cctx = INP(6); const float* w_mod = INP(7); const float* b_mod = INP(8);
        if (bid < 192) {
            LAS float* sc = (LAS float*)lds;
            LAS float* red = (LAS float*)(lds + 20480);
            for (int idx = tid; idx < 5 * 1024; idx += NWAVES * 64) { const int ci = idx >> 10, k = idx & 1023; const float cv = ci == 0 ? cctx[k] : cvec[(ci - 1) * 1024 + k]; sc[idx] = fsilu(cv); }
            __syncthreads();
            const int l = bid / 96, col = (bid % 96) * 32 + (lane & 31), kh = lane >> 5;
            const float* wp = w_mod + (size_t)l * 1024 * 3072 + (size_t)(wave * 128 + kh) * 3072 + col;
            float a0 = 0.f, a1 = 0.f, a2 = 0.f, a3 = 0.f, a4 = 0.f;
            float wvs[64];
#pragma unroll
            for (int i = 0; i < 64; ++i) wvs[i] = wp[(size_t)(2 * i) * 3072];
#pragma unroll
            for (int i = 0; i < 64; ++i) { const float wv = wvs[i]; const int kk = wave * 128 + 2 * i + kh;
                a0 += sc[kk] * wv; a1 += sc[1024 + kk] * wv; a2 += sc[2048 + kk] * wv; a3 += sc[3072 + kk] * wv; a4 += sc[4096 + kk] * wv; }
            a0 += __shfl_xor(a0, 32); a1 += __shfl_xor(a1, 32); a2 += __shfl_xor(a2, 32); a3 += __shfl_xor(a3, 32); a4 += __shfl_xor(a4, 32);
            if (lane < 32) { red[(wave * 5 + 0) * 32 + lane] = a0; red[(wave * 5 + 1) * 32 + lane] = a1; red[(wave * 5 + 2) * 32 + lane] = a2; red[(wave * 5 + 3) * 32 + lane] = a3; red[(wave * 5 + 4) * 32 + lane] = a4; }
            __syncthreads();
            if (tid < 160) { const int ci = tid >> 5, c = tid & 31; float s = b_mod[l * 3072 + (bid % 96) * 32 + c];
#pragma unroll
                for (int w = 0; w < 8; ++w) s += red[(w * 5 + ci) * 32 + c];
                modv[(size_t)(l * 5 + ci) * 3072 + (bid % 96) * 32 + c] = s; }
            __syncthreads();
        }
    }
    }
#endif
    grid.sync();
#define GRID_BAR() xcd_barrier(bar)

#ifndef SKIP_PD
    asm volatile("; MARK_PD" ::: "memory");
    { PHASE_LOCALS();
        {
        unsigned char* ws = WSP; const float* w_in = INP(11); const float* w_out = INP(12);
        bf16* Wt_in = (bf16*)(ws + WS_WIN); bf16* Wt_out = (bf16*)(ws + WS_WOUT);
        LAS float* scr = (LAS float*)(lds + wave * 16384);
        constexpr int I_IN = 16 * 88, I_OUT = 16 * 32;
        if (wave >= 6)
        for (int it = vcu * 2 + (wave - 6); it < 2 * I_IN + 2 * I_OUT; it += 2 * G) {
            if (it < 2 * I_IN) {
                const int l = it / I_IN, r = it % I_IN, kb = r / 88, nb = r % 88, tile = nb >> 3, g8 = nb & 7;
                const int nlog = tile * 256 + 64 * (g8 & 3) + 32 * (g8 >> 2), nsrc = nlog < 2560 ? nlog : nlog + 16;
                p0_transpose_item(w_in + (size_t)l * 1024 * 2832, 2832, nsrc, Wt_in + (size_t)l * NIN * 1024, 1024, tile * 256 + 32 * g8, scr, 64 * kb, lane);
            } else {
                const int r2 = it - 2 * I_IN, l = r2 / I_OUT, r = r2 % I_OUT, kb = r / 32, nb = r % 32;
                p0_transpose_item(w_out + (size_t)l * 1024 * 1024, 1024, 32 * nb, Wt_out + (size_t)l * 1024 * 1024, 1024, 32 * nb, scr, 64 * kb, lane);
            }
        }
        const int gt = vcu * (NWAVES * 64) + tid, NGT = G * NWAVES * 64;
        for (int idx = gt; idx < 2 * 256 * 1024; idx += NGT) { const int l = idx >> 18, r = (idx >> 10) & 255, k = idx & 1023;
            const float v = r < 16 ? w_in[(size_t)l * 1024 * 2832 + (size_t)k * 2832 + 2560 + r] : 0.f;
            Wt_in[(size_t)l * NIN * 1024 + (size_t)(2816 + r) * 1024 + k] = (bf16)f2bf(v); }
        }
        if (wave < 6) pd_rows<4>(MISC, 0, 0, NTOK, vcu * 6 + wave, G * 6, lane);
        ctx_rows(MISC, 0, vcu * (NWAVES * 64) + tid, G * NWAVES * 64);
    }
#endif
    GRID_BAR();
    for (int l = 0; l < 2; ++l) {
#ifndef SKIP_PA
    asm volatile("; MARK_PA" ::: "memory");
    { PHASE_LOCALS();
        {
            unsigned char* ws = WSP; float* out = OUTP;
            bf16* Hb = (bf16*)(ws + WS_H); bf16* Wt_in = (bf16*)(ws + WS_WIN);
            pg8::Gemm g{Hb, Wt_in + (size_t)l * NIN * 1024, NTOK, NIN, 1024};
            {
                LAS float* tabw = (LAS float*)(lds + pg8::STAGE_BYTES); const float* rope = (const float*)(ws + WS_ROPE); const float* qn = INP(15) + l * 64; const float* kn = INP(16) + l * 64;
                for (int i = tid; i < 2048; i += NWAVES * 64) tabw[i] = rope[i];
                if (tid < 64) tabw[2048 + tid] = qn[tid]; else if (tid < 128) tabw[2048 + tid] = kn[tid - 64];
                else if (tid < 136) tabw[2176 + tid - 128] = INP(18)[l * 8 + tid - 128]; else if (tid < 144) tabw[2184 + tid - 136] = INP(19)[l * 8 + tid - 136];
                __syncthreads();
            }
            pg8::EpiIn E{ws, out + OUT_K + (size_t)l * 256 * 128, out + OUT_V + (size_t)l * 256 * 128,
                         (const LAS float*)(lds + pg8::STAGE_BYTES), 0};
            const int x = bid & 7, j = bid >> 3;
#pragma nounroll
            for (int c = 0; c < 2; ++c) {
                pg8::PaOrder S; S.x = x; S.j = j; S.r0 = 2 * c; S.nr = c == 0 ? 2 : (j < 4 ? 3 : 2);
                pg8::gemm_phase<pg8::EpiIn, pg8::PaOrder, true, true>(lds, g, S, E);
                if (c == 1 && j >= 4 && j < 16) pa_thin_unit(MISC, lds, l, 12 * x + (j < 12 ? j : j - 12), wave, lane);
                xcd_arrive(bar, 4 + 2 * l + c);
            }
        }
    }
#endif
#ifndef SKIP_PB1
        asm volatile("; MARK_SKIP_PB1" ::: "memory");
        { PHASE_LOCALS();
        {
#ifdef PROBE_PB1
            const bool dry = (rep_ == 0);
#else
            const bool dry = false;
#endif
            unsigned char* ws = WSP; bf16* X2 = (bf16*)(ws + WS_X2);
            xcd_wait(bar, 4 + 2 * l);
            const bf16* Qb = (const bf16*)(ws + WS_Q); const bf16* KPb = (const bf16*)(ws + WS_KP); const bf16* VPb = (const bf16*)(ws + WS_VP); const bf16* KSb = (const bf16*)(ws + WS_KS); const bf16* VSb = (const bf16*)(ws + WS_VS);
            for (int k = vcu; k < 512; k += G) {
                const int su = ((k & 255) >> 5) * 64 + (k & 31) + 32 * (k >> 8);
                const int xg = su >> 6, b = xg >> 1, kvh = xg & 1, h = kvh * 4 + ((su & 63) >> 4), qb = su & 15;
                const size_t r0 = (size_t)NPR + (size_t)b * 4096 + (size_t)qb * 256;
                attn_body::attn_unit<8>((const attn_body::bf16*)(Qb + r0 * 512 + h * 64), 512, (const attn_body::bf16*)(KSb + (size_t)b * 4352 * 128 + kvh * 64), (const attn_body::bf16*)(VSb + (size_t)b * 4352 * 128 + kvh * 64), 128,
                                        (attn_body::bf16*)(X2 + r0 * 1024 + 256 + h * 64), 1024, 68, (char*)lds_raw, dry);
            }
            for (int k = vcu; k < 256; k += G) {
                const int b = k >> 3, h = k & 7; const size_t r0 = (size_t)b * 256;
                attn_body::attn_unit<8>((const attn_body::bf16*)(Qb + r0 * 512 + h * 64), 512, (const attn_body::bf16*)(KPb + r0 * 128 + (h >> 2) * 64), (const attn_body::bf16*)(VPb + r0 * 128 + (h >> 2) * 64), 128,
                                        (attn_body::bf16*)(X2 + r0 * 1024 + 256 + h * 64), 1024, 4, (char*)lds_raw, dry);
            }
        }
        }
#endif
#ifndef SKIP_D1
        asm volatile("; MARK_SKIP_D1" ::: "memory");
        { PHASE_LOCALS();
        {
            unsigned char* ws = WSP; const float* conv_w = INP(17); const bf16* Zb = (const bf16*)(ws + WS_Z); const float* BG = (const float*)(ws + WS_BG); unsigned char* DN = ws + WS_DN;
            const int dir = wave >> 2, gwv = wave & 3;
            LAS unsigned char* db = lds + DN_DIRB + dir * DN_DIRSZ;
            LAS float* sc_beta = (LAS float*)(db + DN_SC); LAS float* sc_gc = sc_beta + 64; LAS float* sc_egc = sc_beta + 128; LAS float* sc_edec = sc_beta + 192; LAS float* sc_egl = sc_beta + 256;
#define DN_PREFETCH(it_) do { const int cg_ = (it_) >> 2, h_ = (it_) & 3, r0_ = cg_ * 64; \
        const int sq0_ = r0_ < NPR ? (r0_ & ~255) : NPR + ((r0_ - NPR) & ~4095), L_ = r0_ < NPR ? 256 : 4096, tb_ = r0_ - sq0_ + 8 * wave - 2; \
        const bf16* zq_ = Zb + (size_t)sq0_ * 1024 + 256 + h_ * 64 + lane; \
        bf16 rq_[11], rk_[11], rv_[11]; \
        _Pragma("unroll") for (int j_ = 0; j_ < 11; ++j_) { const int tt_ = tb_ + j_, tc_ = min(max(tt_, 0), L_ - 1); const bf16* p_ = zq_ + (size_t)tc_ * 1024; rq_[j_] = p_[0]; rk_[j_] = p_[256]; rv_[j_] = p_[512]; }     \
        _Pragma("unroll") for (int j_ = 0; j_ < 11; ++j_) { const int tt_ = tb_ + j_; const bool ok_ = (tt_ >= 0 && tt_ < L_); pfq[j_] = ok_ ? bf1(rq_[j_]) : 0.f; pfk[j_] = ok_ ? bf1(rk_[j_]) : 0.f; pfv[j_] = ok_ ? bf1(rv_[j_]) : 0.f; } \
        const float* cw_ = conv_w + (size_t)l * 4 * 768 + h_ * 64 + lane; \
        _Pragma("unroll") for (int j_ = 0; j_ < 4; ++j_) { pfw[j_] = cw_[j_ * 768]; pfw[4 + j_] = cw_[j_ * 768 + 256]; pfw[8 + j_] = cw_[j_ * 768 + 512]; } \
        const float* bg_ = BG + (size_t)(r0_ + lane) * 16; pfb[0] = bg_[dir * 4 + h_]; pfb[1] = bg_[8 + dir * 4 + h_]; } while (0)
            xcd_wait(bar, 5 + 2 * l);
            const int xj = vcu >> 5, jj = vcu & 31; int it0, itstep, itend;
            if (jj < 4) { it0 = xj * 4 + jj; itstep = 32; itend = 96; }
            else if (jj < 16) { it0 = 96 + xj * 12 + (jj - 4); itstep = 96; itend = 672; }
            else { it0 = 672 + xj * 16 + (jj - 16); itstep = 128; itend = 1536; }
            for (int it = it0; it < itend; it += itstep) {
                const int cgi = it >> 2, h = it & 3;
                {
                    float pfq[11], pfk[11], pfv[11], pfw[12], pfb[2];
                    DN_PREFETCH(it);
                    float xq[11], xk[11], xv[11], wq[4], wk[4], wv[4];
#pragma unroll
                    for (int j = 0; j < 11; ++j) { xq[j] = pfq[j]; xk[j] = pfk[j]; xv[j] = pfv[j]; }
#pragma unroll
                    for (int j = 0; j < 4; ++j) { wq[j] = pfw[j]; wk[j] = pfw[4 + j]; wv[j] = pfw[8 + j]; }
                    const float be_pf = pfb[0], g_pf = pfb[1];
#pragma unroll
                    for (int r = 0; r < 8; ++r) {
                        float yq = wq[0] * xq[r] + wq[1] * xq[r + 1] + wq[2] * xq[r + 2] + wq[3] * xq[r + 3];
                        float yk = wk[0] * xk[r] + wk[1] * xk[r + 1] + wk[2] * xk[r + 2] + wk[3] * xk[r + 3];
                        float yv = wv[0] * xv[r] + wv[1] * xv[r + 1] + wv[2] * xv[r + 2] + wv[3] * xv[r + 3];
                        yq = fsilu(yq); yk = fsilu(yk); yv = fsilu(yv);
                        const float sq = wave_sum(yq * yq), sk = wave_sum(yk * yk);
                        const float qv = yq * rsqrtf(sq + EPS) * 0.125f, kv = yk * rsqrtf(sk + EPS);
                        const int i = 8 * wave + r;
                        *(LAS bf16*)(lds + DN_TQN + i * DN_TS + lane * 2) = (bf16)f2bf(qv);
                        const bf16 kb16 = (bf16)f2bf(kv);
                        *(LAS bf16*)(lds + DN_TKN + i * DN_TS + lane * 2) = kb16;
                        *(LAS bf16*)(lds + DN_TKT + lane * DN_TS + i * 2) = kb16;
                        *(LAS bf16*)(lds + DN_TVN + i * DN_TS + lane * 2) = (bf16)f2bf(yv);
                    }
                    if (gwv == 0) {
                        int ln = lane; asm volatile("" : "+v"(ln));
                        const float be = be_pf; float gc = g_pf;
                        if (dir == 0) {
#pragma unroll
                            for (int o = 1; o < 64; o <<= 1) { const float t = __int_as_float(__builtin_amdgcn_ds_bpermute(((ln - o) & 63) << 2, __float_as_int(gc))); if (ln >= o) gc += t; }
                        } else {
#pragma unroll
                            for (int o = 1; o < 64; o <<= 1) { const float t = __int_as_float(__builtin_amdgcn_ds_bpermute(((ln + o) & 63) << 2, __float_as_int(gc))); if (ln + o < 64) gc += t; }
                        }
                        const float gl = __int_as_float(__builtin_amdgcn_ds_bpermute((dir == 0 ? 63 : 0) << 2 | (ln & 0), __float_as_int(gc)));
                        sc_beta[ln] = be; sc_gc[ln] = gc; sc_egc[ln] = __expf(gc); sc_edec[ln] = __expf(gl - gc); if (ln == 0) sc_egl[0] = __expf(gl);
                    }
                }
                __syncthreads();
                f32x4 at[4];
                {
                    const int i = 16 * gwv + fr; bf16x8 xkf[2], xqf[2];
#pragma unroll
                    for (int s = 0; s < 2; ++s) { xkf[s] = *(const LAS bf16x8*)(lds + DN_TKN + i * DN_TS + (32 * s + 8 * fq) * 2); xqf[s] = *(const LAS bf16x8*)(lds + DN_TQN + i * DN_TS + (32 * s + 8 * fq) * 2); }
                    const float gci = sc_gc[i], bei = sc_beta[i]; f32x4 LA = (f32x4){0.f, 0.f, 0.f, 0.f}, LB = LA;
#pragma unroll
                    for (int nt = 0; nt < 4; ++nt) {
                        f32x4 ga = (f32x4){0.f, 0.f, 0.f, 0.f}, qa = (f32x4){0.f, 0.f, 0.f, 0.f};
#pragma unroll
                        for (int s = 0; s < 2; ++s) { const bf16x8 wf = *(const LAS bf16x8*)(lds + DN_TKN + (16 * nt + fr) * DN_TS + (32 * s + 8 * fq) * 2); ga = mfma16(wf, xkf[s], ga); qa = mfma16(wf, xqf[s], qa); }
                        const f32x4 gcj = *(const LAS f32x4*)(sc_gc + 16 * nt + 4 * fq); f32x4 Lv;
#pragma unroll
                        for (int e = 0; e < 4; ++e) { const int j = 16 * nt + 4 * fq + e; const bool incl = dir == 0 ? (j <= i) : (j >= i);
                            const float dec = incl ? __expf(gci - gcj[e]) : 0.f;
                            Lv[e] = (j != i) ? bei * ga[e] * dec : 0.f; at[nt][e] = qa[e] * dec; }
                        *(LAS f32x4*)(db + DN_LF + i * 272 + (16 * nt + 4 * fq) * 4) = Lv;
                        if (nt == gwv) {
                            LA = Lv; const f32x4 bej = *(const LAS f32x4*)(sc_beta + 16 * nt + 4 * fq);
#pragma unroll
                            for (int e = 0; e < 4; ++e) { const int j = 16 * nt + 4 * fq + e; const bool nz = dir == 0 ? (i < j) : (i > j);
                                LB[e] = nz ? bej[e] * ga[e] * __expf(gcj[e] - gci) : 0.f; } }
                    }
                    {
#define DN_CV(v_) __builtin_bit_cast(s16x4, (v2u){pk2((v_)[0], (v_)[1]), pk2((v_)[2], (v_)[3])})
                        const f32x4 zz = (f32x4){0.f, 0.f, 0.f, 0.f};
                        const s16x4 la = DN_CV(LA), lb = DN_CV(LB);
                        const f32x4 M2 = mfma16k16(lb, la, zz), L2 = mfma16k16(la, lb, zz);
                        const s16x4 m2 = DN_CV(M2), l2 = DN_CV(L2);
                        f32x4 X;
#pragma unroll
                        for (int e = 0; e < 4; ++e) X[e] = ((4 * fq + e) == fr ? 1.f : 0.f) - LA[e];
                        X = mfma16k16(l2, DN_CV(X), X);
                        const f32x4 M4 = mfma16k16(l2, m2, zz), L4 = mfma16k16(m2, l2, zz);
                        const s16x4 m4 = DN_CV(M4), l4 = DN_CV(L4);
                        X = mfma16k16(l4, DN_CV(X), X);
                        const f32x4 L8 = mfma16k16(m4, l4, zz);
                        X = mfma16k16(DN_CV(L8), DN_CV(X), X);
                        if (dir == 0) *(LAS v2u*)(db + DN_TI + gwv * 512 + fr * 32 + fq * 8) = (v2u){pk2(X[0], X[1]), pk2(X[2], X[3])};
                        else *(LAS v2u*)(db + DN_TI + (3 - gwv) * 512 + (15 - fr) * 32 + (12 - 4 * fq) * 2) = (v2u){pk2(X[3], X[2]), pk2(X[1], X[0])};
#undef DN_CV
                    }
                }
                __syncthreads();
                if (dir == 0) dn_subst<0>(lds, db, gwv, lane); else dn_subst<1>(lds, db, gwv, lane);
                __syncthreads();
                {
                    const int i = 16 * gwv + fr;
#pragma unroll
                    for (int nt = 0; nt < 4; ++nt) { v2u o; o.x = pk2(at[nt][0], at[nt][1]); o.y = pk2(at[nt][2], at[nt][3]); *(LAS v2u*)(db + DN_LF + i * DN_TS + (16 * nt + 4 * fq) * 2) = o; }
                }
                __syncthreads();
                {
                    const LAS unsigned char* XB = gwv == 0 ? (lds + DN_TKT) : gwv == 1 ? (db + DN_UDT) : (db + DN_LF);
                    const LAS unsigned char* WB = gwv == 0 ? (db + DN_WDT) : gwv == 1 ? (lds + DN_TKT) : gwv == 2 ? (db + DN_WT) : (db + DN_UT);
                    f32x4 acc[4][4];
#pragma unroll
                    for (int mt = 0; mt < 4; ++mt)
#pragma unroll
                        for (int nt = 0; nt < 4; ++nt) acc[mt][nt] = (f32x4){0.f, 0.f, 0.f, 0.f};
#pragma unroll
                    for (int s = 0; s < 2; ++s) { bf16x8 xf[4], wf[4];
#pragma unroll
                        for (int t = 0; t < 4; ++t) { xf[t] = *(const LAS bf16x8*)(XB + (16 * t + fr) * DN_TS + (32 * s + 8 * fq) * 2); wf[t] = *(const LAS bf16x8*)(WB + (16 * t + fr) * DN_TS + (32 * s + 8 * fq) * 2); }
#pragma unroll
                        for (int mt = 0; mt < 4; ++mt)
#pragma unroll
                            for (int nt = 0; nt < 4; ++nt) acc[mt][nt] = mfma16(wf[nt], xf[mt], acc[mt][nt]); }
                    unsigned char* dn = DN + (size_t)((cgi * 4 + h) * 2 + dir) * 32768 + gwv * 8192;
                    const float egl = sc_egl[0];
                    LAS unsigned char* stg = lds + (dir == 0 ? DN_TKN : DN_TVN) + gwv * 2304;
#pragma unroll
                    for (int mt = 0; mt < 4; ++mt) { const int m = 16 * mt + fr; const float egi = sc_egc[m];
#pragma unroll
                        for (int nt = 0; nt < 4; ++nt) { f32x4 v = acc[mt][nt]; int coff = 16 * nt + 4 * fq;
                            if (gwv == 0) { coff = 32 * (nt >> 1) + 8 * fq + 4 * (nt & 1);
#pragma unroll
                                for (int e = 0; e < 4; ++e) v[e] = ((m == 16 * nt + 4 * fq + e) ? egl : 0.f) - v[e]; }
                            else if (gwv == 2) { const v2u qq = *(const LAS v2u*)(lds + DN_TQN + m * DN_TS + (16 * nt + 4 * fq) * 2);
                                v[0] = egi * bflo(qq.x) - v[0]; v[1] = egi * bfhi(qq.x) - v[1]; v[2] = egi * bflo(qq.y) - v[2]; v[3] = egi * bfhi(qq.y) - v[3]; }
                            v2u o; o.x = pk2(v[0], v[1]); o.y = pk2(v[2], v[3]);
                            *(LAS v2u*)(stg + fr * 144 + coff * 2) = o; }
#pragma unroll
                        for (int j = 0; j < 2; ++j) { const int r = (lane >> 3) + 8 * j; const v4u x = *(const LAS v4u*)(stg + r * 144 + (lane & 7) * 16); *(v4u*)(dn + (16 * mt + r) * 128 + (lane & 7) * 16) = x; } }
                }
                __syncthreads();
            }
        }
#undef DN_PREFETCH
        }
#endif
        GRID_BAR();
#ifndef SKIP_SCAN
        asm volatile("; MARK_SKIP_SCAN" ::: "memory");
        { PHASE_LOCALS();
        {
            const bool dry = false;
            unsigned char* ws = WSP; float* out = OUTP; const float* state_in = INP(4); const unsigned char* DN = ws + WS_DN; unsigned char* STb = ws + WS_Z;
            const int xq = vcu >> 5, jq = vcu & 31;
            const int rk = xq * 28 + (jq - 4);
            if (jq < 4) {
                const int sidx = xq * 4 + jq, b = sidx >> 3, h = (sidx >> 1) & 3, dir = sidx & 1, cg0 = 128 + b * 64;
#define SC_OFF(st_) ((size_t)(((cg0 + (dir ? 63 - (st_) : (st_))) * 4 + h) * 2 + dir) * 32768)
#define SC_BAR() asm volatile("s_waitcnt lgkmcnt(0)\n\ts_barrier" ::: "memory")
                const unsigned char* DNs = DN + (size_t)wave * 1024 + (size_t)((lane >> 3) * 128 + (((lane & 7) ^ ((lane >> 3) & 7)) << 4));
                LAS unsigned char* wb = lds + wave * 1024 + lane * 16;
                v4u R[8][2];
#define SC_LD(buf_, st_) do { const unsigned char* dn_ = DNs + SC_OFF(min((st_), 63)); R[buf_][0] = *(const v4u*)dn_; R[buf_][1] = *(const v4u*)(dn_ + 8192); } while (0)
#define SC_PUTB(bi_, sl_, ld_) do { *(LAS v4u*)(wb + (sl_) * 16384) = R[bi_][0]; *(LAS v4u*)(wb + (sl_) * 16384 + 8192) = R[bi_][1]; SC_LD(bi_, (ld_)); SC_BAR(); } while (0)
#define SC_PUT(k_, st_) SC_PUTB(((k_) + 1) & 7, ((k_) + 1) & 1, (st_) + 9)
                if (wave < 4) {
                    const int mt = wave;
                    f32x4 S[4];
                    { const float* sp = state_in + ((size_t)(((b * 2 + l) * 2 + dir) * 4 + h)) * 4096 + 16 * mt + fr;
#pragma unroll
                      for (int nt = 0; nt < 4; ++nt)
#pragma unroll
                          for (int e = 0; e < 4; ++e) S[nt][e] = sp[(16 * nt + 4 * fq + e) * 64]; }
#pragma unroll
                    for (int k = 0; k < 8; ++k) SC_LD(k, k);
                    LAS unsigned char* aM = lds + fr * 128; LAS unsigned char* aN = lds + 8192 + (16 * mt + fr) * 128 + 8 * (fq & 1); const int sw = fr & 7;
                    bf16x8 mfb[2][8]; v2u nfb[2][4];
#define SC_FRAG(q_) do { \
        _Pragma("unroll") for (int nt_ = 0; nt_ < 4; ++nt_) _Pragma("unroll") for (int s_ = 0; s_ < 2; ++s_) mfb[q_][nt_ * 2 + s_] = *(const LAS bf16x8*)(aM + (q_) * 16384 + nt_ * 2048 + (((4 * s_ + fq) ^ sw) << 4)); \
        _Pragma("unroll") for (int nt_ = 0; nt_ < 4; ++nt_) nfb[q_][nt_] = *(const LAS v2u*)(aN + (q_) * 16384 + (((2 * nt_ + (fq >> 1)) ^ sw) << 4)); } while (0)
                    SC_PUTB(0, 0, 8);
                    SC_FRAG(0);
                    __builtin_amdgcn_s_setprio(2);
                    for (int st = 0; st < 64; st += 8) {
#pragma unroll
                        for (int k = 0; k < 8; ++k) {
                            SC_PUT(k, st + k);
                            SC_FRAG((k + 1) & 1);
                            const bf16x8* mf = mfb[k & 1]; const v2u* nf = nfb[k & 1];
                            unsigned sw_[8];
#pragma unroll
                            for (int nt = 0; nt < 4; ++nt) { sw_[2 * nt] = pk2(S[nt][0], S[nt][1]); sw_[2 * nt + 1] = pk2(S[nt][2], S[nt][3]); }
                            { LAS unsigned char* sp_ = lds + 32768 + (k & 1) * 9216 + mt * 2304 + fr * 144 + 8 * fq;
#pragma unroll
                              for (int nt = 0; nt < 4; ++nt) *(LAS v2u*)(sp_ + 32 * nt) = (v2u){sw_[2 * nt], sw_[2 * nt + 1]}; }
                            bf16x8 xs_[2];
#pragma unroll
                            for (int s = 0; s < 2; ++s) xs_[s] = __builtin_bit_cast(bf16x8, (v4u){sw_[4 * s], sw_[4 * s + 1], sw_[4 * s + 2], sw_[4 * s + 3]});
#pragma unroll
                            for (int nt = 0; nt < 4; ++nt) { f32x4 c_ = (f32x4){bflo(nf[nt].x), bfhi(nf[nt].x), bflo(nf[nt].y), bfhi(nf[nt].y)};
                                c_ = mfma16(mf[nt * 2 + 0], xs_[0], c_); c_ = mfma16(mf[nt * 2 + 1], xs_[1], c_); S[nt] = c_; }
                        }
                    }
                    __builtin_amdgcn_s_setprio(0);
                    SC_BAR();
#undef SC_FRAG
                } else {
#pragma unroll
                    for (int k = 0; k < 8; ++k) SC_LD(k, k);
                    SC_PUTB(0, 0, 8);
                    const int c = wave - 4;
                    LAS unsigned char* gs = lds + 32768 + c * 2304 + (lane >> 3) * 144 + (lane & 7) * 16;
                    unsigned char* gd = STb + ((size_t)(16 * c + (lane >> 3)) * 1024 + 256 + (h * 2 + dir) * 64 + (lane & 7) * 8) * 2;
#define SC_OUT(kb_, s_) do { const v4u x0_ = *(const LAS v4u*)(gs + (kb_) * 9216), x1_ = *(const LAS v4u*)(gs + (kb_) * 9216 + 8 * 144); \
        unsigned char* d_ = gd + (size_t)(cg0 + (dir ? 63 - (s_) : (s_))) * (64 * 2048); *(v4u*)d_ = x0_; *(v4u*)(d_ + 8 * 2048) = x1_; } while (0)
                    for (int st = 0; st < 64; st += 8) {
#pragma unroll
                        for (int k = 0; k < 8; ++k) { SC_PUT(k, st + k); if (st + k > 0) SC_OUT((k + 1) & 1, st + k - 1); }
                    }
                    SC_BAR(); SC_OUT(1, 63);
#undef SC_OUT
                }
#undef SC_PUT
#undef SC_PUTB
#undef SC_LD
#undef SC_BAR
#undef SC_OFF
                __syncthreads();
            } else {
            if (rk < 128) {
                const int p = rk * 8 + wave, sidx = p >> 2, mt = p & 3, nch = 4, cg0 = (sidx >> 3) * 4;
                const int b = sidx >> 3, h = (sidx >> 1) & 3, dir = sidx & 1;
                f32x4 S[4];
#pragma unroll
                for (int nt = 0; nt < 4; ++nt) S[nt] = (f32x4){0.f, 0.f, 0.f, 0.f};
                bf16x8 mf[4][8]; v2u nf[4][4];
#define SC_ID(st_) ((size_t)(((cg0 + (dir ? nch - 1 - (st_) : (st_))) * 4 + h) * 2 + dir))
#define SC_LOAD(buf_, st_) do { const unsigned char* dn_ = DN + SC_ID(st_) * 32768; \
    _Pragma("unroll") for (int nt_ = 0; nt_ < 4; ++nt_) _Pragma("unroll") for (int s_ = 0; s_ < 2; ++s_) mf[buf_][nt_ * 2 + s_] = *(const bf16x8*)(dn_ + (16 * nt_ + fr) * 128 + (32 * s_ + 8 * fq) * 2); \
    _Pragma("unroll") for (int nt_ = 0; nt_ < 4; ++nt_) nf[buf_][nt_] = *(const v2u*)(dn_ + 8192 + (16 * mt + fr) * 128 + (16 * nt_ + 4 * fq) * 2); } while (0)
#define SC_STEP(buf_, st_) do { \
    unsigned sw_[8]; \
    _Pragma("unroll") for (int nt_ = 0; nt_ < 4; ++nt_) { sw_[2 * nt_] = pk2(S[nt_][0], S[nt_][1]); sw_[2 * nt_ + 1] = pk2(S[nt_][2], S[nt_][3]); } \
    { LAS unsigned char* sg_ = lds + wave * 18944 + ((st_) & 1) * 2304;        \
      _Pragma("unroll") for (int nt_ = 0; nt_ < 4; ++nt_) *(LAS v2u*)(sg_ + fr * 144 + 8 * fq + 32 * nt_) = (v2u){sw_[2 * nt_], sw_[2 * nt_ + 1]}; \
      unsigned char* sp_ = STb + ((size_t)((cg0 + (dir ? nch - 1 - (st_) : (st_))) * 64 + 16 * mt + (lane >> 3)) * 1024 + 256 + (h * 2 + dir) * 64 + (lane & 7) * 8) * 2; \
      _Pragma("unroll") for (int j_ = 0; j_ < 2; ++j_) { const v4u x_ = *(const LAS v4u*)(sg_ + ((lane >> 3) + 8 * j_) * 144 + (lane & 7) * 16); *(v4u*)(sp_ + j_ * 8 * 2048) = x_; } } \
    bf16x8 xs_[2]; \
    _Pragma("unroll") for (int s_ = 0; s_ < 2; ++s_) xs_[s_] = __builtin_bit_cast(bf16x8, (v4u){sw_[4 * s_], sw_[4 * s_ + 1], sw_[4 * s_ + 2], sw_[4 * s_ + 3]}); \
    _Pragma("unroll") for (int nt_ = 0; nt_ < 4; ++nt_) { f32x4 c_ = (f32x4){bflo(nf[buf_][nt_].x), bfhi(nf[buf_][nt_].x), bflo(nf[buf_][nt_].y), bfhi(nf[buf_][nt_].y)}; \
        c_ = mfma16(mf[buf_][nt_ * 2 + 0], xs_[0], c_); c_ = mfma16(mf[buf_][nt_ * 2 + 1], xs_[1], c_); S[nt_] = c_; } } while (0)
                SC_LOAD(0, 0); SC_LOAD(1, 1); SC_LOAD(2, 2); SC_LOAD(3, 3);
                SC_STEP(0, 0); SC_STEP(1, 1); SC_STEP(2, 2); SC_STEP(3, 3);
#undef SC_STEP
#undef SC_LOAD
#undef SC_ID
                { float* op = out + OUT_S + ((size_t)(((b * 2 + l) * 2 + dir) * 4 + h)) * 4096 + 16 * mt + fr;
#pragma unroll
                    for (int nt = 0; nt < 4; ++nt)
#pragma unroll
                        for (int e = 0; e < 4; ++e) op[(16 * nt + 4 * fq + e) * 64] = S[nt][e]; }
            }
            {
                const float* pool_scale = INP(14); bf16* X2 = (bf16*)(ws + WS_X2); const bf16* Zb = (const bf16*)(ws + WS_Z); const bf16* poolT = (const bf16*)(ws + WS_POOLW);
                const int g = wave & 3, wsz = 2 << g, half = wsz >> 1;
                const int pitA = rk * 8 + wave, pitB0 = 1792 + ((rk + 96) % 224) * 8 + wave; const bool hasB = pitB0 < 3072; const int pitB = hasB ? pitB0 : pitA;
                auto issue = [&](const int pit, v4u (&rr)[6], v4u (&gt)[4]) {
                    const int row0 = (pit >> 2) * 32, seq0 = row0 < NPR ? (row0 & ~255) : NPR + ((row0 - NPR) & ~4095), L = row0 < NPR ? 256 : 4096, tlo = row0 - seq0 - 8;
#pragma unroll
                    for (int j = 0; j < 6; ++j) { const int tc = min(max(tlo + 8 * j + (lane >> 3), 0), L - 1); rr[j] = *(const v4u*)(Zb + (size_t)(seq0 + tc) * 1024 + g * 64 + (lane & 7) * 8); }
#pragma unroll
                    for (int j = 0; j < 4; ++j) gt[j] = *(const v4u*)(X2 + (size_t)(row0 + 8 * j + (lane >> 3)) * 1024 + g * 64 + (lane & 7) * 8);
                };
                v4u rrA[6], gtA[4], rrB[6], gtB[4];
                issue(pitA, rrA, gtA); issue(pitB, rrB, gtB);
                bf16x8 wfr[2][4]; f32x4 psv[4];
                { const bf16* wp = poolT + (size_t)((l * 4 + g) * 64) * 64;
#pragma unroll
                  for (int s = 0; s < 2; ++s)
#pragma unroll
                      for (int nt = 0; nt < 4; ++nt) wfr[s][nt] = *(const bf16x8*)(wp + (size_t)(16 * nt + fr) * 64 + 32 * s + 8 * fq);
#pragma unroll
                  for (int nt = 0; nt < 4; ++nt) psv[nt] = *(const f32x4*)(pool_scale + l * 256 + g * 64 + 16 * nt + 4 * fq); }
                auto body = [&](const int pit, const v4u (&rr)[6], const v4u (&gtr)[4]) {
                    const int row0 = (pit >> 2) * 32;
                    const int seq0 = row0 < NPR ? (row0 & ~255) : NPR + ((row0 - NPR) & ~4095); const int L = row0 < NPR ? 256 : 4096;
                    LAS float* cs = (LAS float*)(lds + wave * 18944);
                    LAS unsigned char* pl = lds + wave * 18944 + 12544;
                    const int t0 = row0 - seq0, tlo = t0 - 8;
                    LAS unsigned char* raw = lds + wave * 18944;
#pragma unroll
                    for (int j = 0; j < 6; ++j) *(LAS v4u*)(raw + (8 * j + (lane >> 3)) * 128 + (lane & 7) * 16) = rr[j];
                    asm volatile("" ::: "memory");
                    bf16 xr[48];
#pragma unroll
                    for (int i = 0; i < 48; ++i) xr[i] = *(const LAS bf16*)(raw + i * 128 + lane * 2);
                    asm volatile("s_waitcnt lgkmcnt(0)" ::: "memory");
                    float run = 0.f; cs[lane] = 0.f;
#pragma unroll
                    for (int i = 0; i < 48; ++i) { const int tt = tlo + i; const float x = (tt >= 0 && tt < L) ? bf1(xr[i]) : 0.f; run += x; cs[(i + 1) * 64 + lane] = run; }
#pragma unroll
                    for (int j = 0; j < 32; ++j) { const int t = t0 + j; const int lo = max(t - half, 0), hi = min(t - half + wsz, L);
                        const float rc = 1.0f / (float)(hi - lo);
                        const float pv = (cs[(hi - tlo) * 64 + lane] - cs[(lo - tlo) * 64 + lane]) * rc - bf1(xr[j + 8]);
                        *(LAS bf16*)(pl + j * 144 + lane * 2) = (bf16)f2bf(pv); }
                    asm volatile("" ::: "memory");
                    bf16x8 xf[2][2];
#pragma unroll
                    for (int mt = 0; mt < 2; ++mt)
#pragma unroll
                        for (int s = 0; s < 2; ++s) xf[mt][s] = *(const LAS bf16x8*)(pl + (16 * mt + fr) * 144 + (32 * s + 8 * fq) * 2);
                    f32x4 acc[2][4];
#pragma unroll
                    for (int mt = 0; mt < 2; ++mt)
#pragma unroll
                        for (int nt = 0; nt < 4; ++nt) acc[mt][nt] = (f32x4){0.f, 0.f, 0.f, 0.f};
#pragma unroll
                    for (int s = 0; s < 2; ++s)
#pragma unroll
                        for (int nt = 0; nt < 4; ++nt)
#pragma unroll
                            for (int mt = 0; mt < 2; ++mt) acc[mt][nt] = mfma16(wfr[s][nt], xf[mt][s], acc[mt][nt]);
                    LAS unsigned char* og = lds + wave * 18944;
#pragma unroll
                    for (int mt = 0; mt < 2; ++mt)
#pragma unroll
                        for (int nt = 0; nt < 4; ++nt) { const f32x4 ps = psv[nt]; const f32x4 a = acc[mt][nt];
                            v2u o; o.x = pk2(a[0] * ps[0], a[1] * ps[1]); o.y = pk2(a[2] * ps[2], a[3] * ps[3]);
                            *(LAS v2u*)(og + (16 * mt + fr) * 144 + (16 * nt + 4 * fq) * 2) = o; }
#pragma unroll
                    for (int j = 0; j < 4; ++j) { const v4u x = *(const LAS v4u*)(og + (8 * j + (lane >> 3)) * 144 + (lane & 7) * 16); const v4u gt = gtr[j]; v4u o;
#pragma unroll
                        for (int e = 0; e < 4; ++e) o[e] = pk2(bflo(x[e]) * bflo(gt[e]), bfhi(x[e]) * bfhi(gt[e]));
                        *(v4u*)(X2 + (size_t)(row0 + 8 * j + (lane >> 3)) * 1024 + g * 64 + (lane & 7) * 8) = dry ? gt : o; }
                    asm volatile("s_waitcnt lgkmcnt(0)" ::: "memory");
                };
                body(pitA, rrA, gtA);
                if (hasB) body(pitB, rrB, gtB);
            }
            }
        }
        }
#endif
        GRID_BAR();
#ifndef SKIP_D3
        asm volatile("; MARK_SKIP_D3" ::: "memory");
        { PHASE_LOCALS();
        {
#ifdef PROBE_D3
            const bool dry = (rep_ == 0);
#else
            const bool dry = false;
#endif
            unsigned char* ws = WSP; const float* o_norm = INP(20); const unsigned char* DN = ws + WS_DN; const unsigned char* STb = ws + WS_Z; bf16* X2 = (bf16*)(ws + WS_X2);
            LAS unsigned char* SST = lds;
            LAS unsigned char* wv = lds + 36864 + wave * 13824;
            const int r8 = lane >> 3, c8 = lane & 7;
            const int pr = wave >> 2, h = (vcu & 1) * 2 + pr, mt = wave & 3;
            v4u sx[4], px[2][2], rx[2][2], gx[2]; f32x4 onv[4];
#pragma unroll
            for (int nt = 0; nt < 4; ++nt) onv[nt] = *(const f32x4*)(o_norm + l * 64 + 16 * nt + 4 * fq);
            auto issue = [&](const int it) {
                const int cgi = (vcu >> 1) + 128 * it; const size_t id0 = (size_t)((cgi * 4 + h) * 2);
                { const int ds = (wave >> 1) & 1; const unsigned char* st = STb + ((size_t)(cgi * 64 + 32 * (wave & 1) + r8) * 1024 + 256 + (h * 2 + ds) * 64 + c8 * 8) * 2;
#pragma unroll
                  for (int j = 0; j < 4; ++j) sx[j] = *(const v4u*)(st + (size_t)j * 8 * 2048); }
#pragma unroll
                for (int d = 0; d < 2; ++d) { const unsigned char* dn = DN + (id0 + d) * 32768 + (16 * mt + r8) * 128 + c8 * 16;
#pragma unroll
                    for (int j = 0; j < 2; ++j) { px[d][j] = *(const v4u*)(dn + 16384 + j * 1024); rx[d][j] = *(const v4u*)(dn + 24576 + j * 1024); } }
                const bf16* xr_ = X2 + (size_t)(cgi * 64 + 16 * mt + r8) * 1024 + 768 + h * 64 + c8 * 8;
#pragma unroll
                for (int j = 0; j < 2; ++j) gx[j] = *(const v4u*)(xr_ + (size_t)j * 8 * 1024);
            };
            issue(0);
#pragma unroll
            for (int it = 0; it < 3; ++it) {
                const int cgi = (vcu >> 1) + 128 * it;
                bf16* xrow = X2 + (size_t)(cgi * 64 + 16 * mt + r8) * 1024 + 768 + h * 64 + c8 * 8;
                __syncthreads();
#pragma unroll
                for (int j = 0; j < 4; ++j) *(LAS v4u*)(SST + (wave >> 1) * 9216 + (32 * (wave & 1) + 8 * j + r8) * 144 + c8 * 16) = sx[j];
#pragma unroll
                for (int d = 0; d < 2; ++d)
#pragma unroll
                    for (int j = 0; j < 2; ++j) { *(LAS v4u*)(wv + d * 2304 + (8 * j + r8) * 144 + c8 * 16) = px[d][j]; *(LAS v4u*)(wv + 4608 + d * 2304 + (8 * j + r8) * 144 + c8 * 16) = rx[d][j]; }
                const v4u g0 = gx[0], g1 = gx[1];
                if (it < 2) issue(it + 1);
                __syncthreads();
                f32x4 acc[4];
#pragma unroll
                for (int nt = 0; nt < 4; ++nt) { const v2u r0 = *(const LAS v2u*)(wv + 4608 + fr * 144 + (16 * nt + 4 * fq) * 2), r1 = *(const LAS v2u*)(wv + 4608 + 2304 + fr * 144 + (16 * nt + 4 * fq) * 2);
                    acc[nt] = (f32x4){bflo(r0.x) + bflo(r1.x), bfhi(r0.x) + bfhi(r1.x), bflo(r0.y) + bflo(r1.y), bfhi(r0.y) + bfhi(r1.y)}; }
#pragma unroll
                for (int d = 0; d < 2; ++d)
#pragma unroll
                    for (int s = 0; s < 2; ++s) { const bf16x8 pf = *(const LAS bf16x8*)(wv + d * 2304 + fr * 144 + 64 * s + 16 * fq);
#pragma unroll
                        for (int nt = 0; nt < 4; ++nt) { const bf16x8 sf = *(const LAS bf16x8*)(SST + (pr * 2 + d) * 9216 + (16 * nt + fr) * 144 + 64 * s + 16 * fq); acc[nt] = mfma16(sf, pf, acc[nt]); } }
                float ss = 0.f;
#pragma unroll
                for (int nt = 0; nt < 4; ++nt) ss += (acc[nt][0] * acc[nt][0] + acc[nt][1] * acc[nt][1]) + (acc[nt][2] * acc[nt][2] + acc[nt][3] * acc[nt][3]);
                ss += __shfl_xor(ss, 16); ss += __shfl_xor(ss, 32);
                const float rinv = rsqrtf(ss * (1.0f / 64.0f) + EPS);
#pragma unroll
                for (int nt = 0; nt < 4; ++nt) { const f32x4 on = onv[nt];
                    v2u o; o.x = pk2(acc[nt][0] * rinv * on[0], acc[nt][1] * rinv * on[1]); o.y = pk2(acc[nt][2] * rinv * on[2], acc[nt][3] * rinv * on[3]);
                    *(LAS v2u*)(wv + 9216 + fr * 144 + (16 * nt + 4 * fq) * 2) = o; }
#pragma unroll
                for (int j = 0; j < 2; ++j) { const v4u x = *(const LAS v4u*)(wv + 9216 + (8 * j + r8) * 144 + c8 * 16); const v4u gt = j == 0 ? g0 : g1; v4u o;
#pragma unroll
                    for (int e = 0; e < 4; ++e) o[e] = pk2(bflo(x[e]) * bflo(gt[e]), bfhi(x[e]) * bfhi(gt[e]));
                    *(v4u*)(xrow + (size_t)j * 8 * 1024) = dry ? gt : o; }
            }
        }
        }
#endif
        GRID_BAR();
#ifndef SKIP_PC
    asm volatile("; MARK_PC" ::: "memory");
    { PHASE_LOCALS();
        {
            unsigned char* ws = WSP; bf16* X2 = (bf16*)(ws + WS_X2); bf16* Wt_out = (bf16*)(ws + WS_WOUT); bf16* Yb = (bf16*)(ws + WS_Z); float* SS = (float*)(ws + WS_SS);
            pg8::Gemm g{X2, Wt_out + (size_t)l * 1024 * 1024, NTOK, 1024, 1024};
            pg8::EpiOut E{Yb, SS};
            const int x = bid & 7, j = bid >> 3;
            const bool isP = j >= 16;
#pragma nounroll
            for (int r = 0; r < 2; ++r) {
                pg8::OneSched S; S.pm = r == 0 ? 8 * x + (j & 7) : 64 + 4 * x + (j & 3); S.pn = r == 0 ? (j >> 3) : (j >> 2);
                pg8::gemm_phase<pg8::EpiOut, pg8::OneSched, true, true>(lds, g, S, E);
                xcd_arrive(bar, 2 * l + r);
                if (r == 0 && isP) { xcd_arrive(bar, 2 * l + 1); break; }
            }
            xcd_wait(bar, 2 * l);
            const int wrk = (x * 16 + (j & 15)) * NWAVES + wave;
#pragma nounroll
            for (int s = 0; s < 2; ++s) {
                if (s == 1) { if (!isP) break; xcd_wait(bar, 2 * l + 1); }
                const int rb = s == 1 ? 16384 : (isP ? 0 : 8192);
                pd_rows<8>(MISC, l + 1, rb, rb + 8192, wrk, 128 * NWAVES, lane);
            }
            if (l == 0) ctx_rows(MISC, 1, vcu * (NWAVES * 64) + tid, G * NWAVES * 64);
        }
    }
#endif
        if (l == 1) break;
        GRID_BAR();
    }
}

extern "C" void kernel_launch(void* const* d_in, const int* in_sizes, int n_in, void* d_out, int out_size, void* d_ws, size_t ws_size, hipStream_t stream) {
    static int grid = 0;
    if (grid == 0) {
        if (n_in != 21 || ws_size < WS_END) { fprintf(stderr, "kernel_launch: unexpected n_in %d or ws %zu\n", n_in, ws_size); grid = -1; return; }
        int dev = 0, cus = 0, per_cu = 0;
        if (hipGetDevice(&dev) != hipSuccess || hipDeviceGetAttribute(&cus, hipDeviceAttributeMultiprocessorCount, dev) != hipSuccess) { grid = -1; return; }
        if (hipFuncSetAttribute((const void*)mk_fwd, hipFuncAttributeMaxDynamicSharedMemorySize, LDS_BYTES) != hipSuccess) { fprintf(stderr, "kernel_launch: hipFuncSetAttribute failed\n"); grid = -1; return; }
        if (hipOccupancyMaxActiveBlocksPerMultiprocessor(&per_cu, (const void*)mk_fwd, NWAVES * 64, LDS_BYTES) != hipSuccess || per_cu < 1) { fprintf(stderr, "kernel_launch: occupancy query says %d\n", per_cu); (void)hipGetLastError(); per_cu = 1; }
        grid = cus;
        if (grid != 256) { fprintf(stderr, "kernel_launch: the phase schedules are laid out for 256 CUs, found %d\n", cus); grid = -1; return; }
    }
    if (grid < 0) return;
    (void)hipMemsetAsync((char*)d_ws + WS_CTL, 0, CTL_ZERO_BYTES, stream);
    Args a{};
    for (int i = 0; i < 21; ++i) a.in[i] = (const float*)d_in[i];
    a.out = (float*)d_out; a.ws = (unsigned char*)d_ws;
    void* kargs[] = {&a};
    hipError_t e = hipLaunchCooperativeKernel((const void*)mk_fwd, dim3(grid), dim3(NWAVES * 64), kargs, LDS_BYTES, stream);
    if (e != hipSuccess) fprintf(stderr, "cooperative launch failed: %s (grid %d)\n", hipGetErrorString(e), grid);
}
```

Measured before the change: 1.141 ms.

## Rebalance phase schedules, dynamic DeltaNet head pool, in-kernel control zeroing

Several changes land together. The input-projection tile order is remapped so the thin decay/beta tile becomes an ordinary GEMM unit and the separate pa_thin_unit path is removed. DeltaNet prep moves from a static split to a few static items followed by an atomic work-claiming pool, with conv inputs prefetched and conv taps staged in LDS. The scan's loader and copy-out waves are split across halves, the chunk solve interleaves two tiles to expose MFMA ILP, and the pool and mix split ratios change. The host memset is replaced by in-kernel zeroing of control words, the xcd barrier spins on the top generation counter, and the per-layer table staging is hoisted into earlier phases. These add risk around barrier-generation correctness and LDS budget.

```diff
diff --git a/kernel.hip b/kernel.hip
--- a/kernel.hip
+++ b/kernel.hip
@@ -25,7 +25,7 @@
 static_assert(WS_END <= 256 * MiB, "ws map");
 constexpr int CW_BAR = 1024;
 constexpr size_t OUT_Y = 0, OUT_K = 25165824, OUT_V = 27262976, OUT_S = 29360128;
-constexpr int RING_BYTES = 152576;
+constexpr int RING_BYTES = 155648;
 constexpr int MISC_OFF = RING_BYTES, LDS_BYTES = RING_BYTES + 512;
 
 namespace pg8 {
@@ -60,7 +60,8 @@
     int x, j, r0, nr;
     __device__ __forceinline__ bool next(int i, Unit& u) const {
         if (i >= nr) return false;
-        const int p = (r0 + i) * 32 + j, ci = p / 12; u.pm = 12 * x + (p - 12 * ci); u.pn = ci < 5 ? ci + 2 : (ci < 7 ? ci - 5 : ci); return true; }
+        const int wg = x * 144 + (r0 + i) * 32 + j, grp = wg / 96, idx = wg - 96 * grp, ci = idx >> 3;
+        u.pm = grp * 8 + (idx & 7); u.pn = ci < 4 ? ci + 2 : (ci < 6 ? ci - 4 : ci); return true; }
     __device__ __forceinline__ void a_ready(const Unit&) const {}
     __device__ __forceinline__ void done(const Unit&) const {}
 };
@@ -602,10 +603,9 @@
             if (og + 1u == (tg + 1u) * nx) xb_add(&bar[XB_TOPGEN], 1u);
             else XB_SPIN(xb_ld(&bar[XB_TOPGEN]) == tg, bar);
             __builtin_amdgcn_fence(__ATOMIC_ACQUIRE, "agent");
-            xb_add(&bar[XB_XGEN(bx)], 1u);
             asm volatile("s_waitcnt vmcnt(0)" ::: "memory");
         } else {
-            XB_SPIN(xb_ld(&bar[XB_XGEN(bx)]) == gen, bar);
+            XB_SPIN(xb_ld(&bar[XB_TOPGEN]) == gen, bar);
             __builtin_amdgcn_fence(__ATOMIC_ACQUIRE, "agent");
             asm volatile("s_waitcnt vmcnt(0)" ::: "memory");
         }
@@ -736,7 +736,8 @@
 constexpr int DN_TS = 144;
 constexpr int DN_TKN = 0, DN_TQN = 9216, DN_TKT = 18432, DN_TVN = 27648, DN_DIRB = 36864, DN_DIRSZ = 57600;
 constexpr int DN_LF = 0, DN_WT = 17408, DN_WDT = 26624, DN_UT = 35840, DN_UDT = 45056, DN_SC = 54272, DN_TI = 55552;
-static_assert(DN_DIRB + 2 * DN_DIRSZ <= RING_BYTES, "DeltaNet LDS map");
+constexpr int DN_TAPS = DN_DIRB + 2 * DN_DIRSZ;
+static_assert(DN_TAPS + 3072 <= RING_BYTES, "DeltaNet LDS map");
 typedef short s16x4 __attribute__((ext_vector_type(4)));
 __device__ __forceinline__ f32x4 mfma16k16(s16x4 a, s16x4 b, f32x4 c) { return __builtin_amdgcn_mfma_f32_16x16x16bf16_1k(a, b, c, 0, 0, 0); }
 #define DN_LAUNDER(x_) asm volatile("" : "+v"(x_))
@@ -774,9 +775,9 @@
     const int cc0 = 32 * (gwv & 1) + fr;
     unsigned xb = (unsigned)(uintptr_t)(lds + (isw ? DN_TKN : DN_TVN)) + cc0 * 2 + (DIR == 0 ? 4 * fq : 12 - 4 * fq) * DN_TS; DN_LAUNDER(xb);
     unsigned rb = (unsigned)(uintptr_t)(db + (isw ? DN_WT : DN_UT)) + cc0 * DN_TS + (DIR == 0 ? 4 * fq : 12 - 4 * fq) * 2; DN_LAUNDER(rb);
+    f32x4 S[2][4], ed[2][4];
 #pragma unroll
     for (int tt = 0; tt < 2; ++tt) {
-        f32x4 S[4], ed[4];
 #pragma unroll
         for (int bi = 0; bi < 4; ++bi) { const int po = (DIR == 0 ? 16 * bi : 48 - 16 * bi);
             f32x4 be = *(const LAS f32x4*)(uintptr_t)(sb + po * 4), eg = *(const LAS f32x4*)(uintptr_t)(sb + 512 + po * 4), dd = *(const LAS f32x4*)(uintptr_t)(sb + 768 + po * 4);
@@ -786,67 +787,46 @@
             f32x4 sv;
 #pragma unroll
             for (int e = 0; e < 4; ++e) sv[e] = be[e] * (isw ? eg[e] * xv[e] : xv[e]);
-            if (DIR == 0) { S[bi] = sv; ed[bi] = dd; } else { S[bi] = (f32x4){sv[3], sv[2], sv[1], sv[0]}; ed[bi] = (f32x4){dd[3], dd[2], dd[1], dd[0]}; } }
+            if (DIR == 0) { S[tt][bi] = sv; ed[tt][bi] = dd; } else { S[tt][bi] = (f32x4){sv[3], sv[2], sv[1], sv[0]}; ed[tt][bi] = (f32x4){dd[3], dd[2], dd[1], dd[0]}; } }
+    }
 #define DN_CVT(v_) __builtin_bit_cast(s16x4, (v2u){pk2((v_)[0], (v_)[1]), pk2((v_)[2], (v_)[3])})
-        const f32x4 zz = (f32x4){0.f, 0.f, 0.f, 0.f}; f32x4 X[4]; s16x4 xb0, xb1, xb2;
-        X[0] = mfma16k16(ti[0], DN_CVT(S[0]), zz); xb0 = DN_CVT(X[0]);
-        S[1] = mfma16k16(al[0], xb0, S[1]); X[1] = mfma16k16(ti[1], DN_CVT(S[1]), zz); xb1 = DN_CVT(X[1]);
-        S[2] = mfma16k16(al[1], xb0, S[2]); S[2] = mfma16k16(al[2], xb1, S[2]); X[2] = mfma16k16(ti[2], DN_CVT(S[2]), zz); xb2 = DN_CVT(X[2]);
-        S[3] = mfma16k16(al[3], xb0, S[3]); S[3] = mfma16k16(al[4], xb1, S[3]); S[3] = mfma16k16(al[5], xb2, S[3]); X[3] = mfma16k16(ti[3], DN_CVT(S[3]), zz);
+    const f32x4 zz = (f32x4){0.f, 0.f, 0.f, 0.f}; f32x4 X[2][4]; s16x4 xb0[2], xb1[2], xb2[2];
+#define DN_BOTH(stmt_) do { { constexpr int tt = 0; stmt_; } { constexpr int tt = 1; stmt_; } } while (0)
+    DN_BOTH(X[tt][0] = mfma16k16(ti[0], DN_CVT(S[tt][0]), zz));
+    DN_BOTH(xb0[tt] = DN_CVT(X[tt][0]));
+    DN_BOTH(S[tt][1] = mfma16k16(al[0], xb0[tt], S[tt][1]));
+    DN_BOTH(S[tt][2] = mfma16k16(al[1], xb0[tt], S[tt][2]));
+    DN_BOTH(S[tt][3] = mfma16k16(al[3], xb0[tt], S[tt][3]));
+    DN_BOTH(X[tt][1] = mfma16k16(ti[1], DN_CVT(S[tt][1]), zz));
+    DN_BOTH(xb1[tt] = DN_CVT(X[tt][1]));
+    DN_BOTH(S[tt][2] = mfma16k16(al[2], xb1[tt], S[tt][2]));
+    DN_BOTH(S[tt][3] = mfma16k16(al[4], xb1[tt], S[tt][3]));
+    DN_BOTH(X[tt][2] = mfma16k16(ti[2], DN_CVT(S[tt][2]), zz));
+    DN_BOTH(xb2[tt] = DN_CVT(X[tt][2]));
+    DN_BOTH(S[tt][3] = mfma16k16(al[5], xb2[tt], S[tt][3]));
+    DN_BOTH(X[tt][3] = mfma16k16(ti[3], DN_CVT(S[tt][3]), zz));
+#undef DN_BOTH
 #undef DN_CVT
 #pragma unroll
-        for (int bi = 0; bi < 4; ++bi) { const f32x4 x = X[bi]; const f32x4 xd = x * ed[bi]; const int po = (DIR == 0 ? 16 * bi : 48 - 16 * bi); v2u o, od;
+    for (int tt = 0; tt < 2; ++tt)
+#pragma unroll
+        for (int bi = 0; bi < 4; ++bi) { const f32x4 x = X[tt][bi]; const f32x4 xd = x * ed[tt][bi]; const int po = (DIR == 0 ? 16 * bi : 48 - 16 * bi); v2u o, od;
             if (DIR == 0) { o.x = pk2(x[0], x[1]); o.y = pk2(x[2], x[3]); od.x = pk2(xd[0], xd[1]); od.y = pk2(xd[2], xd[3]); }
             else { o.x = pk2(x[3], x[2]); o.y = pk2(x[1], x[0]); od.x = pk2(xd[3], xd[2]); od.y = pk2(xd[1], xd[0]); }
             *(LAS v2u*)(uintptr_t)(rb + tt * 16 * DN_TS + po * 2) = o; *(LAS v2u*)(uintptr_t)(rb + 9216 + tt * 16 * DN_TS + po * 2) = od; }
-    }
-}
-
-__device__ __forceinline__ void pa_thin_unit(volatile LAS unsigned* MISC, LAS unsigned char* lds, const int l, const int pm, const int wave, const int lane) {
-    unsigned char* ws = WSP; const unsigned char* Hb = ws + WS_H; const unsigned char* Wt = ws + WS_WIN + ((size_t)l * NIN + 2816) * 2048; float* BG = (float*)(ws + WS_BG);
-    const float* a_log = INP(18) + l * 8; const float* dt_bias = INP(19) + l * 8;
-    const int fr = lane & 15, fq = lane >> 4;
-    const int row0 = pm * 256 + wave * 32;
-    LAS unsigned char* WL = lds;
-    LAS unsigned char* XL = lds + 33024 + wave * 8704;
-    { v4u wv[4];
-#pragma unroll
-      for (int q = 0; q < 4; ++q) wv[q] = *(const v4u*)(Wt + (size_t)(2 * wave + (q >> 1)) * 2048 + (q & 1) * 1024 + lane * 16);
-#pragma unroll
-      for (int q = 0; q < 4; ++q) *(LAS v4u*)(WL + (2 * wave + (q >> 1)) * 2064 + (q & 1) * 1024 + lane * 16) = wv[q]; }
-    const unsigned char* xg = Hb + (size_t)(row0 + (lane >> 4)) * 2048 + (lane & 15) * 16;
-    LAS unsigned char* xs = XL + (lane >> 4) * 272 + (lane & 15) * 16;
-    v4u xa[8], xb[8];
-#define TH_LOAD(dst_, kb_) do { _Pragma("unroll") for (int q_ = 0; q_ < 8; ++q_) dst_[q_] = *(const v4u*)(xg + (size_t)q_ * 4 * 2048 + (kb_) * 256); } while (0)
-#define TH_PUT(src_) do { _Pragma("unroll") for (int q_ = 0; q_ < 8; ++q_) *(LAS v4u*)(xs + q_ * 4 * 272) = src_[q_]; } while (0)
-#define TH_MMA(kb_) do { _Pragma("unroll") for (int s_ = 0; s_ < 4; ++s_) { const bf16x8 wf_ = *(const LAS bf16x8*)(WL + fr * 2064 + ((kb_) * 4 + s_) * 64 + fq * 16); \
-        const bf16x8 x0_ = *(const LAS bf16x8*)(XL + fr * 272 + s_ * 64 + fq * 16), x1_ = *(const LAS bf16x8*)(XL + (16 + fr) * 272 + s_ * 64 + fq * 16); \
-        acc[0] = mfma16(wf_, x0_, acc[0]); acc[1] = mfma16(wf_, x1_, acc[1]); } } while (0)
-    f32x4 acc[2]; acc[0] = (f32x4){0.f, 0.f, 0.f, 0.f}; acc[1] = acc[0];
-    TH_LOAD(xa, 0);
-    __syncthreads();
-#pragma unroll
-    for (int kb = 0; kb < 8; kb += 2) {
-        TH_PUT(xa); TH_LOAD(xb, kb + 1); TH_MMA(kb);
-        TH_PUT(xb); if (kb + 2 < 8) TH_LOAD(xa, kb + 2); TH_MMA(kb + 1);
-    }
-#undef TH_LOAD
-#undef TH_PUT
-#undef TH_MMA
-    f32x4 na, db;
-    { const int jb = (fq & 1) * 4; const f32x4 a = *(const f32x4*)(a_log + jb); db = *(const f32x4*)(dt_bias + jb);
-#pragma unroll
-      for (int e = 0; e < 4; ++e) na[e] = -__builtin_amdgcn_exp2f(1.4426950408889634f * a[e]); }
-#pragma unroll
-    for (int t = 0; t < 2; ++t) { f32x4 o;
-#pragma unroll
-        for (int e = 0; e < 4; ++e) { const float v = acc[t][e];
-            const float sg = __builtin_amdgcn_rcpf(1.0f + __builtin_amdgcn_exp2f(-1.4426950408889634f * v));
-            const float xx = v + db[e];
-            const float sp = fmaxf(xx, 0.f) + 0.6931471805599453f * __builtin_amdgcn_logf(1.0f + __builtin_amdgcn_exp2f(-1.4426950408889634f * fabsf(xx)));
-            o[e] = fq < 2 ? sg : na[e] * sp; }
-        *(f32x4*)(BG + (size_t)(row0 + 16 * t + fr) * 16 + 4 * fq) = o; }
-}
+}
+
+__device__ __forceinline__ void stage_layer_tables(volatile LAS unsigned* MISC, LAS unsigned char* lds, const int l, const int tid, const int vcu) {
+    unsigned char* ws = WSP; const float* conv_w = INP(17);
+    LAS float* tabw = (LAS float*)(lds + pg8::STAGE_BYTES); const float* rope = (const float*)(ws + WS_ROPE); const float* qn = INP(15) + l * 64; const float* kn = INP(16) + l * 64;
+    for (int i = tid; i < 2048; i += NWAVES * 64) tabw[i] = rope[i];
+    if (tid < 64) tabw[2048 + tid] = qn[tid]; else if (tid < 128) tabw[2048 + tid] = kn[tid - 64];
+    else if (tid < 136) tabw[2176 + tid - 128] = INP(18)[l * 8 + tid - 128]; else if (tid < 144) tabw[2184 + tid - 136] = INP(19)[l * 8 + tid - 136];
+    const bool isA = (vcu & 31) < 16; const int h0 = ((isA ? 0 : 640) + (vcu >> 5) * 16 + (vcu & 15)) & 3;
+    for (int i = tid; i < 768; i += NWAVES * 64) { const int j = i / 192, rest = i - 192 * j, sg = rest >> 6, c = rest & 63;
+        ((LAS float*)(lds + DN_TAPS))[(j * 3 + sg) * 64 + c] = conv_w[(size_t)l * 3072 + j * 768 + sg * 256 + h0 * 64 + c]; }
+}
+
 
 __global__ void __launch_bounds__(NWAVES * 64, 2) mk_fwd(Args args) {
     extern __shared__ __attribute__((aligned(16))) unsigned char lds_raw[];
@@ -862,7 +842,7 @@
     __syncthreads();
     if (tid0 < 46) ((LAS unsigned*)(lds + MISC_OFF))[32 + tid0] = ((const unsigned*)&args)[tid0];
     __syncthreads();
-    XcdBarrier bar = xcd_barrier_post((unsigned*)(WSP + WS_CTL) + CW_BAR, MISC + 8);
+    if (tid0 < 64) __hip_atomic_store((unsigned*)(WSP + WS_CTL) + bid * 64 + tid0, 0u, __ATOMIC_RELAXED, __HIP_MEMORY_SCOPE_AGENT);
     cg::grid_group grid = cg::this_grid();
 
 #ifndef SKIP_P0
@@ -907,6 +887,7 @@
     }
 #endif
     grid.sync();
+    XcdBarrier bar = xcd_barrier_post((unsigned*)(WSP + WS_CTL) + CW_BAR, MISC + 8);
 #define GRID_BAR() xcd_barrier(bar)
 
 #ifndef SKIP_PD
@@ -933,6 +914,7 @@
             const float v = r < 16 ? w_in[(size_t)l * 1024 * 2832 + (size_t)k * 2832 + 2560 + r] : 0.f;
             Wt_in[(size_t)l * NIN * 1024 + (size_t)(2816 + r) * 1024 + k] = (bf16)f2bf(v); }
         }
+        stage_layer_tables(MISC, lds, 0, tid, vcu);
         if (wave < 6) pd_rows<4>(MISC, 0, 0, NTOK, vcu * 6 + wave, G * 6, lane);
         ctx_rows(MISC, 0, vcu * (NWAVES * 64) + tid, G * NWAVES * 64);
     }
@@ -946,21 +928,14 @@
             unsigned char* ws = WSP; float* out = OUTP;
             bf16* Hb = (bf16*)(ws + WS_H); bf16* Wt_in = (bf16*)(ws + WS_WIN);
             pg8::Gemm g{Hb, Wt_in + (size_t)l * NIN * 1024, NTOK, NIN, 1024};
-            {
-                LAS float* tabw = (LAS float*)(lds + pg8::STAGE_BYTES); const float* rope = (const float*)(ws + WS_ROPE); const float* qn = INP(15) + l * 64; const float* kn = INP(16) + l * 64;
-                for (int i = tid; i < 2048; i += NWAVES * 64) tabw[i] = rope[i];
-                if (tid < 64) tabw[2048 + tid] = qn[tid]; else if (tid < 128) tabw[2048 + tid] = kn[tid - 64];
-                else if (tid < 136) tabw[2176 + tid - 128] = INP(18)[l * 8 + tid - 128]; else if (tid < 144) tabw[2184 + tid - 136] = INP(19)[l * 8 + tid - 136];
-                __syncthreads();
-            }
             pg8::EpiIn E{ws, out + OUT_K + (size_t)l * 256 * 128, out + OUT_V + (size_t)l * 256 * 128,
                          (const LAS float*)(lds + pg8::STAGE_BYTES), 0};
             const int x = bid & 7, j = bid >> 3;
 #pragma nounroll
             for (int c = 0; c < 2; ++c) {
-                pg8::PaOrder S; S.x = x; S.j = j; S.r0 = 2 * c; S.nr = c == 0 ? 2 : (j < 4 ? 3 : 2);
+                if (c == 1 && j >= 16) { xcd_arrive(bar, 4 + 2 * l + c); break; }
+                pg8::PaOrder S; S.x = x; S.j = j; S.r0 = 4 * c; S.nr = c == 0 ? 4 : 1;
                 pg8::gemm_phase<pg8::EpiIn, pg8::PaOrder, true, true>(lds, g, S, E);
-                if (c == 1 && j >= 4 && j < 16) pa_thin_unit(MISC, lds, l, 12 * x + (j < 12 ? j : j - 12), wave, lane);
                 xcd_arrive(bar, 4 + 2 * l + c);
             }
         }
@@ -1011,47 +986,79 @@
         _Pragma("unroll") for (int j_ = 0; j_ < 4; ++j_) { pfw[j_] = cw_[j_ * 768]; pfw[4 + j_] = cw_[j_ * 768 + 256]; pfw[8 + j_] = cw_[j_ * 768 + 512]; } \
         const float* bg_ = BG + (size_t)(r0_ + lane) * 16; pfb[0] = bg_[dir * 4 + h_]; pfb[1] = bg_[8 + dir * 4 + h_]; } while (0)
             xcd_wait(bar, 5 + 2 * l);
-            const int xj = vcu >> 5, jj = vcu & 31; int it0, itstep, itend;
-            if (jj < 4) { it0 = xj * 4 + jj; itstep = 32; itend = 96; }
-            else if (jj < 16) { it0 = 96 + xj * 12 + (jj - 4); itstep = 96; itend = 672; }
-            else { it0 = 672 + xj * 16 + (jj - 16); itstep = 128; itend = 1536; }
-            for (int it = it0; it < itend; it += itstep) {
+            const bool isA = (vcu & 31) < 16; const int hrank = (vcu >> 5) * 16 + (vcu & 15);
+            v4u xin[3][4];
+#define DN_XIN(it_) do { const int cgi_ = (it_) >> 2, h_ = (it_) & 3; int lnx_ = lane; asm volatile("" : "+v"(lnx_)); const int i_ = 8 * wave + (lnx_ >> 3); \
+        const int r0x_ = cgi_ * 64, sq0x_ = r0x_ < NPR ? (r0x_ & ~255) : NPR + ((r0x_ - NPR) & ~4095), Lx_ = r0x_ < NPR ? 256 : 4096, tx_ = r0x_ - sq0x_ + i_; \
+        _Pragma("unroll") for (int j_ = 0; j_ < 4; ++j_) { const int tc_ = min(max(tx_ - 2 + j_, 0), Lx_ - 1); const bf16* p_ = Zb + (size_t)(sq0x_ + tc_) * 1024 + 256 + h_ * 64 + (lnx_ & 7) * 8; \
+            _Pragma("unroll") for (int sg_ = 0; sg_ < 3; ++sg_) xin[sg_][j_] = *(const v4u*)(p_ + sg_ * 256); } } while (0)
+            DN_XIN((isA ? 0 : 640) + hrank);
+            __builtin_amdgcn_s_waitcnt(0x0F70);
+            const int first = (isA ? 0 : 640) + hrank, hh = first & 3, nstat = isA ? 3 : 5;
+            unsigned* pool_ctr = (unsigned*)(ws + WS_CTL) + 512 + l * 4 + hh;
+            int it = first, kst = 0;
+            for (;;) {
                 const int cgi = it >> 2, h = it & 3;
+                const bool stat_next = kst + 1 < nstat;
+                unsigned claim = 0u;
+                if (!stat_next && tid == 0) claim = __hip_atomic_fetch_add(pool_ctr, 1u, __ATOMIC_RELAXED, __HIP_MEMORY_SCOPE_AGENT);
                 {
-                    float pfq[11], pfk[11], pfv[11], pfw[12], pfb[2];
-                    DN_PREFETCH(it);
-                    float xq[11], xk[11], xv[11], wq[4], wk[4], wv[4];
-#pragma unroll
-                    for (int j = 0; j < 11; ++j) { xq[j] = pfq[j]; xk[j] = pfk[j]; xv[j] = pfv[j]; }
-#pragma unroll
-                    for (int j = 0; j < 4; ++j) { wq[j] = pfw[j]; wk[j] = pfw[4 + j]; wv[j] = pfw[8 + j]; }
+                    float pfb[2];
+                    { const float* bg_ = BG + (size_t)(cgi * 64 + lane) * 16; pfb[0] = bg_[dir * 4 + h]; pfb[1] = bg_[8 + dir * 4 + h]; }
                     const float be_pf = pfb[0], g_pf = pfb[1];
-#pragma unroll
-                    for (int r = 0; r < 8; ++r) {
-                        float yq = wq[0] * xq[r] + wq[1] * xq[r + 1] + wq[2] * xq[r + 2] + wq[3] * xq[r + 3];
-                        float yk = wk[0] * xk[r] + wk[1] * xk[r + 1] + wk[2] * xk[r + 2] + wk[3] * xk[r + 3];
-                        float yv = wv[0] * xv[r] + wv[1] * xv[r + 1] + wv[2] * xv[r + 2] + wv[3] * xv[r + 3];
-                        yq = fsilu(yq); yk = fsilu(yk); yv = fsilu(yv);
-                        const float sq = wave_sum(yq * yq), sk = wave_sum(yk * yk);
-                        const float qv = yq * rsqrtf(sq + EPS) * 0.125f, kv = yk * rsqrtf(sk + EPS);
-                        const int i = 8 * wave + r;
-                        *(LAS bf16*)(lds + DN_TQN + i * DN_TS + lane * 2) = (bf16)f2bf(qv);
-                        const bf16 kb16 = (bf16)f2bf(kv);
-                        *(LAS bf16*)(lds + DN_TKN + i * DN_TS + lane * 2) = kb16;
-                        *(LAS bf16*)(lds + DN_TKT + lane * DN_TS + i * 2) = kb16;
-                        *(LAS bf16*)(lds + DN_TVN + i * DN_TS + lane * 2) = (bf16)f2bf(yv);
+                    {
+                        int ln_ = lane; asm volatile("" : "+v"(ln_));
+                        const int rI = ln_ >> 3, cgp = ln_ & 7, i = 8 * wave + rI;
+                        const int r0_ = cgi * 64, sq0_ = r0_ < NPR ? (r0_ & ~255) : NPR + ((r0_ - NPR) & ~4095), L_ = r0_ < NPR ? 256 : 4096, t_ = r0_ - sq0_ + i;
+                        f32x4 tw[3][4][2];
+                        { const LAS float* cw_ = (const LAS float*)(lds + DN_TAPS) + cgp * 8;
+#pragma unroll
+                          for (int sg = 0; sg < 3; ++sg)
+#pragma unroll
+                              for (int j = 0; j < 4; ++j) { tw[sg][j][0] = *(const LAS f32x4*)(cw_ + (j * 3 + sg) * 64); tw[sg][j][1] = *(const LAS f32x4*)(cw_ + (j * 3 + sg) * 64 + 4); } }
+                        float y[3][8];
+#pragma unroll
+                        for (int sg = 0; sg < 3; ++sg)
+#pragma unroll
+                            for (int c = 0; c < 8; ++c) y[sg][c] = 0.f;
+#pragma unroll
+                        for (int j = 0; j < 4; ++j) { const int tt = t_ - 2 + j; const bool ok = (tt >= 0 && tt < L_);
+#pragma unroll
+                            for (int sg = 0; sg < 3; ++sg)
+#pragma unroll
+                                for (int d = 0; d < 4; ++d) { const unsigned u = ok ? xin[sg][j][d] : 0u;
+                                    y[sg][2 * d] += tw[sg][j][d >> 1][(2 * d) & 3] * bflo(u); y[sg][2 * d + 1] += tw[sg][j][d >> 1][(2 * d + 1) & 3] * bfhi(u); } }
+                        float ssq = 0.f, ssk = 0.f;
+#pragma unroll
+                        for (int c = 0; c < 8; ++c) { y[0][c] = fsilu(y[0][c]); y[1][c] = fsilu(y[1][c]); y[2][c] = fsilu(y[2][c]); ssq += y[0][c] * y[0][c]; ssk += y[1][c] * y[1][c]; }
+                        ssq += __int_as_float(__builtin_amdgcn_update_dpp(0, __float_as_int(ssq), 0xB1, 0xF, 0xF, true)); ssk += __int_as_float(__builtin_amdgcn_update_dpp(0, __float_as_int(ssk), 0xB1, 0xF, 0xF, true));
+                        ssq += __int_as_float(__builtin_amdgcn_update_dpp(0, __float_as_int(ssq), 0x4E, 0xF, 0xF, true)); ssk += __int_as_float(__builtin_amdgcn_update_dpp(0, __float_as_int(ssk), 0x4E, 0xF, 0xF, true));
+                        ssq += __int_as_float(__builtin_amdgcn_update_dpp(0, __float_as_int(ssq), 0x141, 0xF, 0xF, true)); ssk += __int_as_float(__builtin_amdgcn_update_dpp(0, __float_as_int(ssk), 0x141, 0xF, 0xF, true));
+                        const float rq = rsqrtf(ssq + EPS) * 0.125f, rk = rsqrtf(ssk + EPS);
+                        v4u oq, ok8, ov;
+#pragma unroll
+                        for (int d = 0; d < 4; ++d) { oq[d] = pk2(y[0][2 * d] * rq, y[0][2 * d + 1] * rq); ok8[d] = pk2(y[1][2 * d] * rk, y[1][2 * d + 1] * rk); ov[d] = pk2(y[2][2 * d], y[2][2 * d + 1]); }
+                        *(LAS v4u*)(lds + DN_TQN + i * DN_TS + cgp * 16) = oq;
+                        *(LAS v4u*)(lds + DN_TKN + i * DN_TS + cgp * 16) = ok8;
+                        *(LAS v4u*)(lds + DN_TVN + i * DN_TS + cgp * 16) = ov;
+#pragma unroll
+                        for (int d = 0; d < 4; ++d) { *(LAS bf16*)(lds + DN_TKT + (8 * cgp + 2 * d) * DN_TS + i * 2) = (bf16)(ok8[d] & 0xffffu); *(LAS bf16*)(lds + DN_TKT + (8 * cgp + 2 * d + 1) * DN_TS + i * 2) = (bf16)(ok8[d] >> 16); }
                     }
                     if (gwv == 0) {
                         int ln = lane; asm volatile("" : "+v"(ln));
-                        const float be = be_pf; float gc = g_pf;
-                        if (dir == 0) {
-#pragma unroll
-                            for (int o = 1; o < 64; o <<= 1) { const float t = __int_as_float(__builtin_amdgcn_ds_bpermute(((ln - o) & 63) << 2, __float_as_int(gc))); if (ln >= o) gc += t; }
-                        } else {
-#pragma unroll
-                            for (int o = 1; o < 64; o <<= 1) { const float t = __int_as_float(__builtin_amdgcn_ds_bpermute(((ln + o) & 63) << 2, __float_as_int(gc))); if (ln + o < 64) gc += t; }
-                        }
-                        const float gl = __int_as_float(__builtin_amdgcn_ds_bpermute((dir == 0 ? 63 : 0) << 2 | (ln & 0), __float_as_int(gc)));
+                        const float be = be_pf; float gc, gl_;
+                        {
+                            float v = g_pf;
+                            v += __int_as_float(__builtin_amdgcn_update_dpp(0, __float_as_int(v), 0x111, 0xF, 0xF, true));
+                            v += __int_as_float(__builtin_amdgcn_update_dpp(0, __float_as_int(v), 0x112, 0xF, 0xF, true));
+                            v += __int_as_float(__builtin_amdgcn_update_dpp(0, __float_as_int(v), 0x114, 0xF, 0xF, true));
+                            v += __int_as_float(__builtin_amdgcn_update_dpp(0, __float_as_int(v), 0x118, 0xF, 0xF, true));
+                            v += __int_as_float(__builtin_amdgcn_update_dpp(0, __float_as_int(v), 0x142, 0xA, 0xF, false));
+                            v += __int_as_float(__builtin_amdgcn_update_dpp(0, __float_as_int(v), 0x143, 0xC, 0xF, false));
+                            const float tot = __int_as_float(__builtin_amdgcn_readlane(__float_as_int(v), 63));
+                            gc = dir == 0 ? v : tot - v + g_pf;
+                            gl_ = tot; }
+                        const float gl = gl_;
                         sc_beta[ln] = be; sc_gc[ln] = gc; sc_egc[ln] = __expf(gc); sc_edec[ln] = __expf(gl - gc); if (ln == 0) sc_egl[0] = __expf(gl);
                     }
                 }
@@ -1101,7 +1108,12 @@
                 }
                 __syncthreads();
                 if (dir == 0) dn_subst<0>(lds, db, gwv, lane); else dn_subst<1>(lds, db, gwv, lane);
+                if (!stat_next && tid == 0) MISC[100] = claim;
                 __syncthreads();
+                int itn; bool more;
+                if (stat_next) { itn = it + 128; more = true; }
+                else { const unsigned c_ = MISC[100]; more = c_ < 128u; itn = more ? (c_ < 64u ? 384 + 4 * (int)c_ + hh : 1280 + 4 * ((int)c_ - 64) + hh) : it; }
+                DN_XIN(itn);
                 {
                     const int i = 16 * gwv + fr;
 #pragma unroll
@@ -1126,6 +1138,7 @@
                             for (int nt = 0; nt < 4; ++nt) acc[mt][nt] = mfma16(wf[nt], xf[mt], acc[mt][nt]); }
                     unsigned char* dn = DN + (size_t)((cgi * 4 + h) * 2 + dir) * 32768 + gwv * 8192;
                     const float egl = sc_egl[0];
+                    __builtin_amdgcn_s_waitcnt(0x0F70);
                     LAS unsigned char* stg = lds + (dir == 0 ? DN_TKN : DN_TVN) + gwv * 2304;
 #pragma unroll
                     for (int mt = 0; mt < 4; ++mt) { const int m = 16 * mt + fr; const float egi = sc_egc[m];
@@ -1141,10 +1154,13 @@
 #pragma unroll
                         for (int j = 0; j < 2; ++j) { const int r = (lane >> 3) + 8 * j; const v4u x = *(const LAS v4u*)(stg + r * 144 + (lane & 7) * 16); *(v4u*)(dn + (16 * mt + r) * 128 + (lane & 7) * 16) = x; } }
                 }
-                __syncthreads();
+                asm volatile("s_waitcnt lgkmcnt(0)\n\ts_barrier" ::: "memory");
+                if (!more) break;
+                it = itn; ++kst;
             }
         }
 #undef DN_PREFETCH
+#undef DN_XIN
         }
 #endif
         GRID_BAR();
@@ -1155,19 +1171,23 @@
             const bool dry = false;
             unsigned char* ws = WSP; float* out = OUTP; const float* state_in = INP(4); const unsigned char* DN = ws + WS_DN; unsigned char* STb = ws + WS_Z;
             const int xq = vcu >> 5, jq = vcu & 31;
-            const int rk = xq * 28 + (jq - 4);
-            if (jq < 4) {
-                const int sidx = xq * 4 + jq, b = sidx >> 3, h = (sidx >> 1) & 3, dir = sidx & 1, cg0 = 128 + b * 64;
+            const int rk = xq * 24 + (jq - 8);
+            if (jq < 8) {
+                const int sidx = (xq * 8 + jq) >> 1, hf = jq & 1, b = sidx >> 3, h = (sidx >> 1) & 3, dir = sidx & 1, cg0 = 128 + b * 64;
 #define SC_OFF(st_) ((size_t)(((cg0 + (dir ? 63 - (st_) : (st_))) * 4 + h) * 2 + dir) * 32768)
 #define SC_BAR() asm volatile("s_waitcnt lgkmcnt(0)\n\ts_barrier" ::: "memory")
-                const unsigned char* DNs = DN + (size_t)wave * 1024 + (size_t)((lane >> 3) * 128 + (((lane & 7) ^ ((lane >> 3) & 7)) << 4));
-                LAS unsigned char* wb = lds + wave * 1024 + lane * 16;
+                const unsigned lo_ = (unsigned)((lane >> 3) * 128 + (((lane & 7) ^ ((lane >> 3) & 7)) << 4));
+                const unsigned char* DNm = DN + (size_t)wave * 1024 + lo_;
+                const unsigned char* DNn = DN + 8192 + (size_t)(4 * hf + (wave & 3)) * 1024 + lo_;
+                LAS unsigned char* wbm = lds + wave * 1024 + lane * 16;
+                LAS unsigned char* wbn = lds + 8192 + (4 * hf + (wave & 3)) * 1024 + lane * 16;
                 v4u R[8][2];
-#define SC_LD(buf_, st_) do { const unsigned char* dn_ = DNs + SC_OFF(min((st_), 63)); R[buf_][0] = *(const v4u*)dn_; R[buf_][1] = *(const v4u*)(dn_ + 8192); } while (0)
-#define SC_PUTB(bi_, sl_, ld_) do { *(LAS v4u*)(wb + (sl_) * 16384) = R[bi_][0]; *(LAS v4u*)(wb + (sl_) * 16384 + 8192) = R[bi_][1]; SC_LD(bi_, (ld_)); SC_BAR(); } while (0)
-#define SC_PUT(k_, st_) SC_PUTB(((k_) + 1) & 7, ((k_) + 1) & 1, (st_) + 9)
-                if (wave < 4) {
-                    const int mt = wave;
+#define SC_LD2(buf_, st_) do { const size_t o_ = SC_OFF(min((st_), 63)); R[buf_][0] = *(const v4u*)(DNm + o_); R[buf_][1] = *(const v4u*)(DNn + o_); } while (0)
+#define SC_LD1(buf_, st_) do { const size_t o_ = SC_OFF(min((st_), 63)); R[buf_][0] = *(const v4u*)(DNm + o_); } while (0)
+#define SC_PUTB2(bi_, sl_, ld_) do { *(LAS v4u*)(wbm + (sl_) * 16384) = R[bi_][0]; *(LAS v4u*)(wbn + (sl_) * 16384) = R[bi_][1]; SC_LD2(bi_, (ld_)); SC_BAR(); } while (0)
+#define SC_PUTB1(bi_, sl_, ld_) do { *(LAS v4u*)(wbm + (sl_) * 16384) = R[bi_][0]; SC_LD1(bi_, (ld_)); SC_BAR(); } while (0)
+                if (wave < 2) {
+                    const int mt = 2 * hf + wave;
                     f32x4 S[4];
                     { const float* sp = state_in + ((size_t)(((b * 2 + l) * 2 + dir) * 4 + h)) * 4096 + 16 * mt + fr;
 #pragma unroll
@@ -1175,25 +1195,25 @@
 #pragma unroll
                           for (int e = 0; e < 4; ++e) S[nt][e] = sp[(16 * nt + 4 * fq + e) * 64]; }
 #pragma unroll
-                    for (int k = 0; k < 8; ++k) SC_LD(k, k);
+                    for (int k = 0; k < 8; ++k) SC_LD2(k, k);
                     LAS unsigned char* aM = lds + fr * 128; LAS unsigned char* aN = lds + 8192 + (16 * mt + fr) * 128 + 8 * (fq & 1); const int sw = fr & 7;
                     bf16x8 mfb[2][8]; v2u nfb[2][4];
 #define SC_FRAG(q_) do { \
         _Pragma("unroll") for (int nt_ = 0; nt_ < 4; ++nt_) _Pragma("unroll") for (int s_ = 0; s_ < 2; ++s_) mfb[q_][nt_ * 2 + s_] = *(const LAS bf16x8*)(aM + (q_) * 16384 + nt_ * 2048 + (((4 * s_ + fq) ^ sw) << 4)); \
         _Pragma("unroll") for (int nt_ = 0; nt_ < 4; ++nt_) nfb[q_][nt_] = *(const LAS v2u*)(aN + (q_) * 16384 + (((2 * nt_ + (fq >> 1)) ^ sw) << 4)); } while (0)
-                    SC_PUTB(0, 0, 8);
+                    SC_PUTB2(0, 0, 8);
                     SC_FRAG(0);
                     __builtin_amdgcn_s_setprio(2);
                     for (int st = 0; st < 64; st += 8) {
 #pragma unroll
                         for (int k = 0; k < 8; ++k) {
-                            SC_PUT(k, st + k);
+                            SC_PUTB2((k + 1) & 7, (k + 1) & 1, st + k + 9);
                             SC_FRAG((k + 1) & 1);
                             const bf16x8* mf = mfb[k & 1]; const v2u* nf = nfb[k & 1];
                             unsigned sw_[8];
 #pragma unroll
                             for (int nt = 0; nt < 4; ++nt) { sw_[2 * nt] = pk2(S[nt][0], S[nt][1]); sw_[2 * nt + 1] = pk2(S[nt][2], S[nt][3]); }
-                            { LAS unsigned char* sp_ = lds + 32768 + (k & 1) * 9216 + mt * 2304 + fr * 144 + 8 * fq;
+                            { LAS unsigned char* sp_ = lds + 32768 + (k & 1) * 9216 + wave * 2304 + fr * 144 + 8 * fq;
 #pragma unroll
                               for (int nt = 0; nt < 4; ++nt) *(LAS v2u*)(sp_ + 32 * nt) = (v2u){sw_[2 * nt], sw_[2 * nt + 1]}; }
                             bf16x8 xs_[2];
@@ -1207,25 +1227,35 @@
                     __builtin_amdgcn_s_setprio(0);
                     SC_BAR();
 #undef SC_FRAG
+                } else if (wave < 4) {
+#pragma unroll
+                    for (int k = 0; k < 8; ++k) SC_LD2(k, k);
+                    SC_PUTB2(0, 0, 8);
+                    for (int st = 0; st < 64; st += 8) {
+#pragma unroll
+                        for (int k = 0; k < 8; ++k) SC_PUTB2((k + 1) & 7, (k + 1) & 1, st + k + 9);
+                    }
+                    SC_BAR();
                 } else {
 #pragma unroll
-                    for (int k = 0; k < 8; ++k) SC_LD(k, k);
-                    SC_PUTB(0, 0, 8);
-                    const int c = wave - 4;
+                    for (int k = 0; k < 8; ++k) SC_LD1(k, k);
+                    SC_PUTB1(0, 0, 8);
+                    const int c = wave & 1; const bool cp = wave < 6;
                     LAS unsigned char* gs = lds + 32768 + c * 2304 + (lane >> 3) * 144 + (lane & 7) * 16;
-                    unsigned char* gd = STb + ((size_t)(16 * c + (lane >> 3)) * 1024 + 256 + (h * 2 + dir) * 64 + (lane & 7) * 8) * 2;
-#define SC_OUT(kb_, s_) do { const v4u x0_ = *(const LAS v4u*)(gs + (kb_) * 9216), x1_ = *(const LAS v4u*)(gs + (kb_) * 9216 + 8 * 144); \
-        unsigned char* d_ = gd + (size_t)(cg0 + (dir ? 63 - (s_) : (s_))) * (64 * 2048); *(v4u*)d_ = x0_; *(v4u*)(d_ + 8 * 2048) = x1_; } while (0)
+                    unsigned char* gd = STb + ((size_t)(16 * (2 * hf + c) + (lane >> 3)) * 1024 + 256 + (h * 2 + dir) * 64 + (lane & 7) * 8) * 2;
+#define SC_OUT(kb_, s_) do { if (cp) { const v4u x0_ = *(const LAS v4u*)(gs + (kb_) * 9216), x1_ = *(const LAS v4u*)(gs + (kb_) * 9216 + 8 * 144); \
+        unsigned char* d_ = gd + (size_t)(cg0 + (dir ? 63 - (s_) : (s_))) * (64 * 2048); *(v4u*)d_ = x0_; *(v4u*)(d_ + 8 * 2048) = x1_; } } while (0)
                     for (int st = 0; st < 64; st += 8) {
 #pragma unroll
-                        for (int k = 0; k < 8; ++k) { SC_PUT(k, st + k); if (st + k > 0) SC_OUT((k + 1) & 1, st + k - 1); }
+                        for (int k = 0; k < 8; ++k) { SC_PUTB1((k + 1) & 7, (k + 1) & 1, st + k + 9); if (st + k > 0) SC_OUT((k + 1) & 1, st + k - 1); }
                     }
                     SC_BAR(); SC_OUT(1, 63);
 #undef SC_OUT
                 }
-#undef SC_PUT
-#undef SC_PUTB
-#undef SC_LD
+#undef SC_PUTB1
+#undef SC_PUTB2
+#undef SC_LD1
+#undef SC_LD2
 #undef SC_BAR
 #undef SC_OFF
                 __syncthreads();
@@ -1266,7 +1296,7 @@
             {
                 const float* pool_scale = INP(14); bf16* X2 = (bf16*)(ws + WS_X2); const bf16* Zb = (const bf16*)(ws + WS_Z); const bf16* poolT = (const bf16*)(ws + WS_POOLW);
                 const int g = wave & 3, wsz = 2 << g, half = wsz >> 1;
-                const int pitA = rk * 8 + wave, pitB0 = 1792 + ((rk + 96) % 224) * 8 + wave; const bool hasB = pitB0 < 3072; const int pitB = hasB ? pitB0 : pitA;
+                const int pitA = rk * 8 + wave, pitB0 = 1536 + ((rk + 64) % 192) * 8 + wave; const bool hasB = pitB0 < 3072; const int pitB = hasB ? pitB0 : pitA;
                 auto issue = [&](const int pit, v4u (&rr)[6], v4u (&gt)[4]) {
                     const int row0 = (pit >> 2) * 32, seq0 = row0 < NPR ? (row0 & ~255) : NPR + ((row0 - NPR) & ~4095), L = row0 < NPR ? 256 : 4096, tlo = row0 - seq0 - 8;
 #pragma unroll
@@ -1428,6 +1458,7 @@
             pg8::EpiOut E{Yb, SS};
             const int x = bid & 7, j = bid >> 3;
             const bool isP = j >= 16;
+            if (l == 0) stage_layer_tables(MISC, lds, 1, tid, vcu);
 #pragma nounroll
             for (int r = 0; r < 2; ++r) {
                 pg8::OneSched S; S.pm = r == 0 ? 8 * x + (j & 7) : 64 + 4 * x + (j & 3); S.pn = r == 0 ? (j >> 3) : (j >> 2);
@@ -1464,7 +1495,7 @@
         if (grid != 256) { fprintf(stderr, "kernel_launch: the phase schedules are laid out for 256 CUs, found %d\n", cus); grid = -1; return; }
     }
     if (grid < 0) return;
-    (void)hipMemsetAsync((char*)d_ws + WS_CTL, 0, CTL_ZERO_BYTES, stream);
+    static_assert(CTL_ZERO_BYTES == 256 * 64 * 4, "the kernel zeroes 64 control words per workgroup");
     Args a{};
     for (int i = 0; i < 21; ++i) a.in[i] = (const float*)d_in[i];
     a.out = (float*)d_out; a.ws = (unsigned char*)d_ws;
```

After: 1.085 ms. -4.9%, faster.
